# Kernel tuning notes

Hardware: AMD Instinct MI355X
Metric: run time of the kernel (lower is better)

The kernel has to match this reference:

```python
"""One inference step of a 4-layer hybrid streaming encoder trunk (Hymba-style parallel head groups).

Each layer: adaLN(c) -> RMSNorm -> single combined input projection whose columns are split into
  group A: HGRN2 gated linear recurrence with state expansion (8 heads, dk = dv = 128)
  group B: RetNet multi-scale retention with rotary positions (4 heads, dk = dv = 256)
both in chunkwise form (CHUNK = 64 positions per block, exact per-token causal), per-head RMSNorm + swish
output gate, concat -> single output projection -> adaLN-gated residual; then RMSNorm -> adaLN ->
squared-ReLU MLP (4*D_MODEL) -> adaLN-gated residual. Final RMSNorm.

Inputs:
  x_prompt  (BATCH, SEQ, D_MODEL)        first SEQ frames of new streams, positions 0..SEQ-1
  x_sample  (DEC_BATCH, DEC_SEQ, D_MODEL) next frames of running streams, positions PAST_LEN..PAST_LEN+DEC_SEQ-1
  state_hgrn (DEPTH, DEC_BATCH, H_A, HGRN_DK, HGRN_DV) carried HGRN2 matrix state of the sample streams
  state_ret  (DEPTH, DEC_BATCH, H_B, RET_DK, RET_DV)   carried retention matrix state of the sample streams
  c_prompt (BATCH, D_MODEL), c_sample (DEC_BATCH, D_MODEL) per-sequence conditioning vectors
  weights (stacked over DEPTH where per-layer; lb_logits shared across layers).
Outputs (tuple):
  y_prompt (BATCH, SEQ, D_MODEL), y_sample (DEC_BATCH, DEC_SEQ, D_MODEL),
  new_state_hgrn_prompt (DEPTH, BATCH, H_A, HGRN_DK, HGRN_DV), new_state_ret_prompt (DEPTH, BATCH, H_B, RET_DK, RET_DV),
  new_state_hgrn_sample (DEPTH, DEC_BATCH, H_A, HGRN_DK, HGRN_DV), new_state_ret_sample (DEPTH, DEC_BATCH, H_B, RET_DK, RET_DV)
"""
import jax, jax.numpy as jnp
from jax import lax

D_MODEL = 2048
BATCH = 1
SEQ = 8192
DEPTH = 4
DEC_BATCH = 8
DEC_SEQ = 64
PAST_LEN = 2048

CHUNK = 64
D_MIX = D_MODEL
D_A = D_MIX // 2
D_B = D_MIX - D_A
HGRN_DK = 128
H_A = D_A // HGRN_DK
HGRN_DV = D_A // H_A
H_B = 4
RET_DK = D_B // H_B
RET_DV = D_B // H_B
D_FF = 4 * D_MODEL
N_PROJ = 4 * D_A + 4 * D_B
N_MOD = 6
EPS = 1e-6
ROPE_BASE = 10000.0


def rms_norm(x, g):
    xf = x.astype(jnp.float32)
    y = xf * lax.rsqrt(jnp.mean(xf * xf, axis=-1, keepdims=True) + EPS)
    return y * g.astype(jnp.float32)


def to_chunks(t, c):
    b, l, h, d = t.shape
    return t.reshape(b, l // c, c, h, d).transpose(1, 0, 3, 2, 4)


def from_chunks(t):
    n, b, h, c, d = t.shape
    return t.transpose(1, 0, 3, 2, 4).reshape(b, n * c, h, d)


def rope(x, pos):
    half = x.shape[-1] // 2
    inv_freq = 1.0 / (ROPE_BASE ** jnp.linspace(0.0, 1.0, half, dtype=jnp.float32))
    ang = pos[:, None] * inv_freq[None, :]
    cos = jnp.cos(ang)[None, :, None, :]
    sin = jnp.sin(ang)[None, :, None, :]
    x1, x2 = x[..., :half], x[..., half:]
    return jnp.concatenate([x1 * cos - x2 * sin, x2 * cos + x1 * sin], axis=-1)


def hgrn2_chunkwise(q, k, v, log_f, s0):
    """S_t = diag(f_t) S_{t-1} + k_t v_t^T, o_t = S_t^T q_t; q,k,log_f (B,L,H,DK), v (B,L,H,DV), s0 (B,H,DK,DV)."""
    L = q.shape[1]
    c = min(CHUNK, L)
    mask = jnp.tril(jnp.ones((c, c), dtype=bool))
    xs = (to_chunks(q, c), to_chunks(k, c), to_chunks(v, c), to_chunks(log_f, c))

    def step(S, inp):
        qc, kc, vc, gc = inp
        b = jnp.cumsum(gc, axis=2)
        o_inter = jnp.einsum('bhtk,bhkv->bhtv', qc * jnp.exp(b), S)
        diff = b[:, :, :, None, :] - b[:, :, None, :, :]
        decay = jnp.exp(jnp.where(mask[None, None, :, :, None], diff, -jnp.inf))
        A = jnp.einsum('bhtk,bhsk,bhtsk->bhts', qc, kc, decay)
        o = o_inter + jnp.einsum('bhts,bhsv->bhtv', A, vc)
        b_last = b[:, :, -1:, :]
        S_new = jnp.exp(b_last[:, :, 0, :])[..., None] * S + jnp.einsum('bhsk,bhsv->bhkv', kc * jnp.exp(b_last - b), vc)
        return S_new, o

    s_final, o = lax.scan(step, s0.astype(jnp.float32), xs)
    return from_chunks(o), s_final


def retention_chunkwise(q, k, v, log_gamma, s0):
    """S_n = gamma_h S_{n-1} + k_n^T v_n, o_n = q_n S_n; q,k (B,L,H,DK), v (B,L,H,DV), s0 (B,H,DK,DV)."""
    L = q.shape[1]
    c = min(CHUNK, L)
    idx = jnp.arange(c, dtype=jnp.float32)
    lg = log_gamma[:, None, None]
    dmat = jnp.where(jnp.tril(jnp.ones((c, c), dtype=bool))[None],
                     jnp.exp((idx[:, None] - idx[None, :])[None] * lg), 0.0)
    xi = jnp.exp((idx + 1.0)[None, :] * log_gamma[:, None])[..., None]
    zeta = jnp.exp((c - 1.0 - idx)[None, :] * log_gamma[:, None])[..., None]
    g_c = jnp.exp(c * log_gamma)[:, None, None]
    xs = (to_chunks(q, c), to_chunks(k, c), to_chunks(v, c))

    def step(S, inp):
        qc, kc, vc = inp
        A = jnp.einsum('bhtk,bhsk->bhts', qc, kc) * dmat
        o = jnp.einsum('bhts,bhsv->bhtv', A, vc) + jnp.einsum('bhtk,bhkv->bhtv', qc, S) * xi
        S_new = g_c * S + jnp.einsum('bhsk,bhsv->bhkv', kc * zeta, vc)
        return S_new, o

    s_final, o = lax.scan(step, s0.astype(jnp.float32), xs)
    return from_chunks(o), s_final


def mixer(h, pos, s_a, s_b, lb, w_in, g_hn, g_rn, w_out, log_gamma):
    B, L, _ = h.shape
    proj = (h.astype(w_in.dtype) @ w_in).astype(jnp.float32)
    cuts = [D_A, 2 * D_A, 3 * D_A, 4 * D_A, 4 * D_A + D_B, 4 * D_A + 2 * D_B, 4 * D_A + 3 * D_B]
    qa, fa, ia, ga, qb, kb, vb, gb = jnp.split(proj, cuts, axis=-1)
    q_a = jax.nn.silu(qa.reshape(B, L, H_A, HGRN_DK))
    lb_h = lb.astype(jnp.float32).reshape(H_A, HGRN_DK)
    f = lb_h + (1.0 - lb_h) * jax.nn.sigmoid(fa.reshape(B, L, H_A, HGRN_DK))
    o_a, s_a_new = hgrn2_chunkwise(q_a, 1.0 - f, ia.reshape(B, L, H_A, HGRN_DV), jnp.log(f), s_a)
    o_a = rms_norm(o_a, g_hn.reshape(H_A, HGRN_DV)) * jax.nn.silu(ga.reshape(B, L, H_A, HGRN_DV))
    q_b = rope(qb.reshape(B, L, H_B, RET_DK), pos)
    k_b = rope(kb.reshape(B, L, H_B, RET_DK), pos) * (RET_DK ** -0.5)
    o_b, s_b_new = retention_chunkwise(q_b, k_b, vb.reshape(B, L, H_B, RET_DV), log_gamma, s_b)
    o_b = rms_norm(o_b, g_rn.reshape(H_B, RET_DV)) * jax.nn.silu(gb.reshape(B, L, H_B, RET_DV))
    o = jnp.concatenate([o_a.reshape(B, L, D_A), o_b.reshape(B, L, D_B)], axis=-1)
    return o.astype(w_out.dtype) @ w_out, s_a_new, s_b_new


def trunk(x, c, pos, s_a, s_b, lb_all, log_gamma, w_ada, b_ada, norm1_g, norm2_g, w_in,
          hgrn_norm_g, ret_norm_g, w_out, w_up, w_down, final_g):
    new_a, new_b = [], []
    c_act = jax.nn.silu(c.astype(jnp.float32))
    for l in range(DEPTH):
        mod = c_act @ w_ada[l].astype(jnp.float32) + b_ada[l].astype(jnp.float32)
        sh1, sc1, gt1, sh2, sc2, gt2 = [m[:, None, :] for m in jnp.split(mod, N_MOD, axis=-1)]
        h = rms_norm(x, norm1_g[l]) * (1.0 + sc1) + sh1
        o, sa, sb = mixer(h, pos, s_a[l], s_b[l], lb_all[l], w_in[l], hgrn_norm_g[l], ret_norm_g[l], w_out[l], log_gamma)
        x = (x.astype(jnp.float32) + gt1 * o.astype(jnp.float32)).astype(x.dtype)
        new_a.append(sa)
        new_b.append(sb)
        h = rms_norm(x, norm2_g[l]) * (1.0 + sc2) + sh2
        u = jnp.square(jax.nn.relu(h.astype(w_up.dtype) @ w_up[l]))
        y = u @ w_down[l]
        x = (x.astype(jnp.float32) + gt2 * y.astype(jnp.float32)).astype(x.dtype)
    y_out = rms_norm(x, final_g).astype(x.dtype)
    return y_out, jnp.stack(new_a, axis=0), jnp.stack(new_b, axis=0)


def setup_inputs(seed: int = 0) -> dict:
    key = jax.random.key(seed)
    ks = jax.random.split(key, 20)
    f32 = jnp.float32
    nrm = lambda k, shape, s: jax.random.normal(k, shape, f32) * s
    return {
        "x_prompt": nrm(ks[0], (BATCH, SEQ, D_MODEL), 1.0),
        "x_sample": nrm(ks[1], (DEC_BATCH, DEC_SEQ, D_MODEL), 1.0),
        "state_hgrn": nrm(ks[2], (DEPTH, DEC_BATCH, H_A, HGRN_DK, HGRN_DV), 0.5),
        "state_ret": nrm(ks[3], (DEPTH, DEC_BATCH, H_B, RET_DK, RET_DV), 0.5),
        "c_prompt": nrm(ks[4], (BATCH, D_MODEL), 1.0),
        "c_sample": nrm(ks[5], (DEC_BATCH, D_MODEL), 1.0),
        "lb_logits": nrm(ks[6], (DEPTH, D_A), 0.5),
        "w_ada": nrm(ks[7], (DEPTH, D_MODEL, N_MOD * D_MODEL), 0.5 * D_MODEL ** -0.5),
        "b_ada": nrm(ks[8], (DEPTH, N_MOD * D_MODEL), 0.02),
        "norm1_g": 1.0 + nrm(ks[9], (DEPTH, D_MODEL), 0.02),
        "norm2_g": 1.0 + nrm(ks[10], (DEPTH, D_MODEL), 0.02),
        "w_in": nrm(ks[11], (DEPTH, D_MODEL, N_PROJ), D_MODEL ** -0.5),
        "hgrn_norm_g": 1.0 + nrm(ks[12], (DEPTH, D_A), 0.02),
        "ret_norm_g": 1.0 + nrm(ks[13], (DEPTH, D_B), 0.02),
        "w_out": nrm(ks[14], (DEPTH, D_MIX, D_MODEL), D_MIX ** -0.5),
        "w_up": nrm(ks[15], (DEPTH, D_MODEL, D_FF), D_MODEL ** -0.5),
        "w_down": nrm(ks[16], (DEPTH, D_FF, D_MODEL), D_FF ** -0.5),
        "final_g": 1.0 + nrm(ks[17], (D_MODEL,), 0.02),
    }


def reference(x_prompt, x_sample, state_hgrn, state_ret, c_prompt, c_sample, lb_logits, w_ada, b_ada,
              norm1_g, norm2_g, w_in, hgrn_norm_g, ret_norm_g, w_out, w_up, w_down, final_g):
    p = jax.nn.softmax(lb_logits.astype(jnp.float32), axis=0)
    cs = jnp.cumsum(p, axis=0)
    lb_all = cs - cs[0:1]
    log_gamma = jnp.log1p(-jnp.exp2(-5.0 - jnp.arange(H_B, dtype=jnp.float32)))
    weights = (w_ada, b_ada, norm1_g, norm2_g, w_in, hgrn_norm_g, ret_norm_g, w_out, w_up, w_down, final_g)
    bp, lp = x_prompt.shape[0], x_prompt.shape[1]
    ls = x_sample.shape[1]
    pos_p = jnp.arange(lp, dtype=jnp.float32)
    pos_s = PAST_LEN + jnp.arange(ls, dtype=jnp.float32)
    zeros_a = jnp.zeros((DEPTH, bp, H_A, HGRN_DK, HGRN_DV), jnp.float32)
    zeros_b = jnp.zeros((DEPTH, bp, H_B, RET_DK, RET_DV), jnp.float32)
    y_prompt, sa_p, sb_p = trunk(x_prompt, c_prompt, pos_p, zeros_a, zeros_b, lb_all, log_gamma, *weights)
    y_sample, sa_s, sb_s = trunk(x_sample, c_sample, pos_s, state_hgrn, state_ret, lb_all, log_gamma, *weights)
    return (y_prompt, y_sample, sa_p, sb_p, sa_s, sb_s)
```

## Files before the change

### kernel.hip

```cpp
#include <hip/hip_runtime.h>
#include <cstdio>
#include <cstdint>
__device__ __forceinline__ int row_pos(int row) { return row < 8192 ? row : 2048 + ((row - 8192) & 63); }
__device__ __forceinline__ int row_seq(int row) { return row < 8192 ? 0 : 1 + ((row - 8192) >> 6); }
namespace pg8 {
#define PG8_LAS __attribute__((address_space(3)))
typedef unsigned short bf16_t;
typedef short bf16x8 __attribute__((ext_vector_type(8)));
typedef float f32x4 __attribute__((ext_vector_type(4)));
typedef unsigned u32x4 __attribute__((ext_vector_type(4)));
typedef unsigned u32x2 __attribute__((ext_vector_type(2)));
constexpr int BM = 256, BK = 64, HALF = 128, HTB = HALF * BK * 2  , STAGE_BYTES = 8 * HTB, NXCD = 8, WGM = 8;

__host__ __device__ __forceinline__ int lds_byte(int r, int c) { const int st = (r >> 4) * 2 + (c >> 5), rr = r & 15, cc = c & 31, ob = rr * 64 + cc * 2; return st * 1024 + (ob ^ (((ob >> 9) & 1) << 5)); }
__host__ __device__ __forceinline__ void stage_rc(int b, int& R, int& C) { const int st = b / 1024, sb = b % 1024, swz = sb ^ (((sb >> 9) & 1) << 5); R = (st >> 1) * 16 + swz / 64; C = (st & 1) * 32 + (swz % 64) / 2; }
__host__ __device__ __forceinline__ int perm32(int rho) { const int n = rho >> 4, i = rho & 15; return 8 * (i >> 2) + 4 * n + (i & 3); }

struct Unit { int pm, pn, kt0, nt, slab, qa, qh; };
struct Gemm { const bf16_t* A; const bf16_t* Bt; int M, N, K; };

struct StaticOrder {
    int nM, nN, nwg, G, c, ntk;
    __host__ __device__ void init(int M, int N, int K, int G_, int c_) { nM = M / BM; nN = N / BM; nwg = nM * nN; G = G_; c = c_; ntk = K / BK; }
    __host__ __device__ bool next(int i, Unit& u) const {
        const long L = (long)i * G + c; if (L >= nwg) return false;
        int wgid = (int)L; { const int q = nwg / NXCD, r = nwg % NXCD, xcd = wgid % NXCD, off = wgid / NXCD; wgid = (xcd < r ? xcd * (q + 1) : r * (q + 1) + (xcd - r) * q) + off; }
        const int nig = WGM * nN, gid = wgid / nig, fm = gid * WGM, gsz = (nM - fm) < WGM ? (nM - fm) : WGM;
        u.pm = fm + ((wgid % nig) % gsz); u.pn = (wgid % nig) / gsz; u.kt0 = 0; u.nt = ntk; u.slab = -1; u.qa = -1; u.qh = 0; return true;
    }
    __device__ __forceinline__ void a_ready(const Unit&) const {}
    __device__ __forceinline__ void done(const Unit&) const {}
};

struct ResidOrder {
    StaticOrder so; int G, c, nks, ntk, nsub, nmine;
    __host__ __device__ void init(int K, int nks_, int G_, int c_) { so.init(8192, 2048, K, G_, c_); G = G_; c = c_; nks = nks_; ntk = (K / BK) / nks; nsub = 16 * nks; nmine = c < nsub ? (nsub - c + G - 1) / G : 0; }
    __host__ __device__ bool next(int i, Unit& u) const {
        if (i < nmine) { const int s = c + i * G, su = s / nks, ks = s % nks; u.pm = 32 + (su >> 3); u.pn = su & 7; u.kt0 = ks * ntk; u.nt = ntk; u.slab = ks; u.qa = -1; u.qh = 0; return true; }
        return so.next(i - nmine, u);
    }
    __device__ __forceinline__ void a_ready(const Unit&) const {}
    __device__ __forceinline__ void done(const Unit&) const {}
};

struct QuarterOrder {
    int nN, G, c, ntk, nsub;
    __host__ __device__ void init(int N, int K, int G_, int c_) { nN = N / BM; G = G_; c = c_; ntk = K / BK; nsub = 2 * nN * 4; }
    __host__ __device__ bool next(int i, Unit& u) const {
        const int s = c + i * G; if (s >= nsub) return false;
        const int q = s / (2 * nN), t = s % (2 * nN);
        u.pm = 32 + t / nN; u.pn = t % nN; u.kt0 = 0; u.nt = ntk; u.slab = -1; u.qa = q >> 1; u.qh = q & 1; return true;
    }
    __device__ __forceinline__ void a_ready(const Unit&) const {}
    __device__ __forceinline__ void done(const Unit&) const {}
};

__device__ __forceinline__ unsigned cvt_pk_bf16(float lo, float hi) { unsigned r; asm volatile("v_cvt_pk_bf16_f32 %0, %1, %2" : "=v"(r) : "v"(lo), "v"(hi)); return r; }
__device__ __forceinline__ float fast_rcp(float x) { return __builtin_amdgcn_rcpf(x); }
__device__ __forceinline__ float silu_f(float x) { return x * fast_rcp(1.0f + __expf(-x)); }

struct EpiInProj {
    static constexpr bool PERM = true, AFTER_DRAIN = false;
    bf16_t* P; float* LF; const float* lb; const float* rc; const float* rs;
    __device__ __forceinline__ void operator()(const f32x4 (&acc)[2][2][4][2], const Unit& u, int wr, int wc, int fr, int fq) const {
        const int seg = u.pn >> 2;
        const int row0 = u.pm * BM + wr * 64 + fr;
        const int colg0 = u.pn * BM + wc * 32 + 8 * fq;
        if (seg == 4 || seg == 5) {
            const float ksc = (seg == 5) ? 0.0625f : 1.0f;
            const int j0 = wc * 32 + 8 * fq;
#pragma unroll
            for (int ai = 0; ai < 2; ++ai)
#pragma unroll
                for (int m = 0; m < 4; ++m) {
                    if (u.qa >= 0 && (ai != u.qa || (m >> 1) != u.qh)) continue;
                    const int row = row0 + ai * HALF + m * 16; const int pos = row_pos(row);
                    const f32x4 c0 = *(const f32x4*)(rc + (size_t)pos * 128 + j0), c1 = *(const f32x4*)(rc + (size_t)pos * 128 + j0 + 4);
                    const f32x4 s0 = *(const f32x4*)(rs + (size_t)pos * 128 + j0), s1 = *(const f32x4*)(rs + (size_t)pos * 128 + j0 + 4);
                    const f32x4 x1a = acc[ai][0][m][0], x1b = acc[ai][0][m][1], x2a = acc[ai][1][m][0], x2b = acc[ai][1][m][1];
                    const f32x4 o1a = (x1a * c0 - x2a * s0) * ksc, o1b = (x1b * c1 - x2b * s1) * ksc;
                    const f32x4 o2a = (x2a * c0 + x1a * s0) * ksc, o2b = (x2b * c1 + x1b * s1) * ksc;
                    bf16_t* rowp = P + (size_t)row * 8192 + colg0;
                    u32x4 w; w.x = cvt_pk_bf16(o1a[0], o1a[1]); w.y = cvt_pk_bf16(o1a[2], o1a[3]); w.z = cvt_pk_bf16(o1b[0], o1b[1]); w.w = cvt_pk_bf16(o1b[2], o1b[3]);
                    *(u32x4*)(rowp) = w;
                    w.x = cvt_pk_bf16(o2a[0], o2a[1]); w.y = cvt_pk_bf16(o2a[2], o2a[3]); w.z = cvt_pk_bf16(o2b[0], o2b[1]); w.w = cvt_pk_bf16(o2b[2], o2b[3]);
                    *(u32x4*)(rowp + HALF) = w;
                }
        } else if (seg == 1) {
#pragma unroll
            for (int bj = 0; bj < 2; ++bj) {
                const int cs = colg0 + bj * HALF - 1024;
                const f32x4 lb0 = *(const f32x4*)(lb + cs), lb1 = *(const f32x4*)(lb + cs + 4);
#pragma unroll
                for (int ai = 0; ai < 2; ++ai)
#pragma unroll
                    for (int m = 0; m < 4; ++m) {
                        if (u.qa >= 0 && (ai != u.qa || (m >> 1) != u.qh)) continue;
                        const int row = row0 + ai * HALF + m * 16;
                        f32x4 lf0, lf1, k0, k1;
#pragma unroll
                        for (int e = 0; e < 4; ++e) {
                            { const float x = acc[ai][bj][m][0][e], l = lb0[e]; const float sg = fast_rcp(1.0f + __expf(-x)), sn = fast_rcp(1.0f + __expf(x)); lf0[e] = __logf(l + (1.0f - l) * sg); k0[e] = (1.0f - l) * sn; }
                            { const float x = acc[ai][bj][m][1][e], l = lb1[e]; const float sg = fast_rcp(1.0f + __expf(-x)), sn = fast_rcp(1.0f + __expf(x)); lf1[e] = __logf(l + (1.0f - l) * sg); k1[e] = (1.0f - l) * sn; }
                        }
                        float* lfp = LF + (size_t)row * 1024 + cs; *(f32x4*)lfp = lf0; *(f32x4*)(lfp + 4) = lf1;
                        u32x4 w; w.x = cvt_pk_bf16(k0[0], k0[1]); w.y = cvt_pk_bf16(k0[2], k0[3]); w.z = cvt_pk_bf16(k1[0], k1[1]); w.w = cvt_pk_bf16(k1[2], k1[3]);
                        *(u32x4*)(P + (size_t)row * 8192 + colg0 + bj * HALF) = w;
                    }
            }
        } else {
            const bool act = (seg == 0 || seg == 3 || seg == 7);
#pragma unroll
            for (int ai = 0; ai < 2; ++ai)
#pragma unroll
                for (int m = 0; m < 4; ++m) { if (u.qa >= 0 && (ai != u.qa || (m >> 1) != u.qh)) continue;
                    bf16_t* rowp = P + (size_t)(row0 + ai * HALF + m * 16) * 8192 + colg0;
#pragma unroll
                    for (int bj = 0; bj < 2; ++bj) { f32x4 v0 = acc[ai][bj][m][0], v1 = acc[ai][bj][m][1];
                        if (act) {
#pragma unroll
                            for (int e = 0; e < 4; ++e) { v0[e] = silu_f(v0[e]); v1[e] = silu_f(v1[e]); } }
                        u32x4 w; w.x = cvt_pk_bf16(v0[0], v0[1]); w.y = cvt_pk_bf16(v0[2], v0[3]); w.z = cvt_pk_bf16(v1[0], v1[1]); w.w = cvt_pk_bf16(v1[2], v1[3]);
                        *(u32x4*)(rowp + bj * HALF) = w; } }
        }
    }
};
struct EpiRelu2 {
    static constexpr bool PERM = true, AFTER_DRAIN = false;
    bf16_t* O; int ldc;
    __device__ __forceinline__ void operator()(const f32x4 (&acc)[2][2][4][2], const Unit& u, int wr, int wc, int fr, int fq) const {
        const int row0 = u.pm * BM + wr * 64 + fr, col0 = u.pn * BM + wc * 32 + 8 * fq;
#pragma unroll
        for (int ai = 0; ai < 2; ++ai)
#pragma unroll
            for (int m = 0; m < 4; ++m) { if (u.qa >= 0 && (ai != u.qa || (m >> 1) != u.qh)) continue;
                bf16_t* rowp = O + (size_t)(row0 + ai * HALF + m * 16) * ldc + col0;
#pragma unroll
                for (int bj = 0; bj < 2; ++bj) { f32x4 v0 = acc[ai][bj][m][0], v1 = acc[ai][bj][m][1];
#pragma unroll
                    for (int e = 0; e < 4; ++e) { const float a = fmaxf(v0[e], 0.f), b = fmaxf(v1[e], 0.f); v0[e] = a * a; v1[e] = b * b; }
                    u32x4 w; w.x = cvt_pk_bf16(v0[0], v0[1]); w.y = cvt_pk_bf16(v0[2], v0[3]); w.z = cvt_pk_bf16(v1[0], v1[1]); w.w = cvt_pk_bf16(v1[2], v1[3]);
                    *(u32x4*)(rowp + bj * HALF) = w; } }
    }
};
struct EpiResid {
    static constexpr bool PERM = false, AFTER_DRAIN = false;
    float* X; const float* gate; float* slab;
    __device__ __forceinline__ void operator()(const f32x4 (&acc)[2][2][4][2], const Unit& u, int wr, int wc, int fr, int fq) const {
        const int row0 = u.pm * BM + wr * 64 + fr, col0 = u.pn * BM + wc * 32 + 4 * fq;
        if (u.slab >= 0) {
            float* sp = slab + ((size_t)u.slab * 512 + (row0 - 8192)) * 2048 + col0;
#pragma unroll
            for (int ai = 0; ai < 2; ++ai)
#pragma unroll
                for (int m = 0; m < 4; ++m) { float* rowp = sp + (size_t)(ai * HALF + m * 16) * 2048;
#pragma unroll
                    for (int bj = 0; bj < 2; ++bj)
#pragma unroll
                        for (int n = 0; n < 2; ++n) *(f32x4*)(rowp + bj * HALF + n * 16) = acc[ai][bj][m][n]; }
            return;
        }
        f32x4 gv[2][2];
#pragma unroll
        for (int bj = 0; bj < 2; ++bj)
#pragma unroll
            for (int n = 0; n < 2; ++n) gv[bj][n] = *(const f32x4*)(gate + col0 + bj * HALF + n * 16);
#pragma unroll
        for (int ai = 0; ai < 2; ++ai)
#pragma unroll
            for (int m = 0; m < 4; ++m) { float* rowp = X + (size_t)(row0 + ai * HALF + m * 16) * 2048 + col0;
#pragma unroll
                for (int bj = 0; bj < 2; ++bj)
#pragma unroll
                    for (int n = 0; n < 2; ++n) { const f32x4 xv = *(const f32x4*)(rowp + bj * HALF + n * 16); *(f32x4*)(rowp + bj * HALF + n * 16) = xv + gv[bj][n] * acc[ai][bj][m][n]; }
                asm volatile("" ::: "memory"); }
    }
};
template <class Epi, class Sched, bool ALIGN_EPI = false, bool SP2 = false, int QM = 0>
__device__ __forceinline__ void gemm_phase(PG8_LAS unsigned char* lds, const Gemm g, const Sched& S, const Epi& E) {
    int tid_l = threadIdx.x; asm volatile("" : "+v"(tid_l));
    const int tid = tid_l, wid = __builtin_amdgcn_readfirstlane(tid >> 6), lane = tid & 63, wr = wid >> 2, wc = wid & 3, fr = lane & 15, fq = lane >> 4;
    const int K = g.K;
    unsigned voffA[2], voffB[2];
#pragma unroll
    for (int i = 0; i < 2; ++i) { int R, C; stage_rc(tid * 16 + i * 8192, R, C); const int Rb = Epi::PERM ? ((R & ~31) + perm32(R & 31)) : R;
        voffA[i] = (unsigned)(R * K + C) * 2u; voffB[i] = (unsigned)(Rb * K + C) * 2u; }
    const size_t kstep = (size_t)(BK * 2);
    const size_t hstep = (size_t)HALF * K * 2;
    const size_t tstep = 2 * hstep;
    const unsigned ldsw = (unsigned)wid * 1024u;
    const int aoff = lds_byte(wr * 64 + fr, fq * 8), boff = lds_byte(wc * 32 + fr, fq * 8);
#define PG8_SA(b, h) (((b) * 2 + (h)) * HTB)
#define PG8_SB(b, h) ((4 + (b) * 2 + (h)) * HTB)
#define PG8_STAGE(bufoff, gbase, voff) do { _Pragma("unroll") for (int _i = 0; _i < 2; ++_i) \
        __builtin_amdgcn_global_load_lds((const unsigned*)((const char*)(gbase) + (voff)[_i]), (PG8_LAS unsigned*)(lds + (bufoff) + ldsw + _i * 8192), 16, 0, 0); } while (0)
#define PG8_LDA(dst, b, h) do { if (!QM || (h) == q_a) { _Pragma("unroll") for (int m = 0; m < 4; ++m) _Pragma("unroll") for (int k = 0; k < 2; ++k) dst[m][k] = *(const PG8_LAS bf16x8*)(lds + PG8_SA(b, h) + aoff + m * 2048 + k * 1024); } } while (0)
#define PG8_LDB(dst, b, h) do { _Pragma("unroll") for (int n = 0; n < 2; ++n) _Pragma("unroll") for (int k = 0; k < 2; ++k) dst[n][k] = *(const PG8_LAS bf16x8*)(lds + PG8_SB(b, h) + boff + n * 2048 + k * 1024); } while (0)
#define PG8_MMA(ai, bj, At, Bt) do { if (!QM || (ai) == q_a) { __builtin_amdgcn_s_setprio(1); _Pragma("unroll") for (int m = 0; m < 4; ++m) { if (!QM || (m >> 1) == q_h) { _Pragma("unroll") for (int n = 0; n < 2; ++n) _Pragma("unroll") for (int k = 0; k < 2; ++k) \
        acc[ai][bj][m][n] = __builtin_amdgcn_mfma_f32_16x16x32_bf16(Bt[n][k], At[m][k], acc[ai][bj][m][n], 0, 0, 0); } } __builtin_amdgcn_s_setprio(0); } } while (0)
#define PG8_WAIT_V(n) asm volatile("s_waitcnt vmcnt(" #n ")" ::: "memory")
#define PG8_WAIT_L(n) asm volatile("s_waitcnt lgkmcnt(" #n ")" ::: "memory")
#define PG8_BAR __builtin_amdgcn_s_barrier()
#define PG8_SCHED __builtin_amdgcn_sched_barrier(0)
    Unit cur, nxt; int ui = 0;
    if (!S.next(0, cur)) return;
    int q_a = cur.qa, q_h = cur.qh; (void)q_a; (void)q_h;
    f32x4 acc[2][2][4][2];
#pragma unroll
    for (int a = 0; a < 2; ++a)
#pragma unroll
        for (int b = 0; b < 2; ++b)
#pragma unroll
            for (int m = 0; m < 4; ++m)
#pragma unroll
                for (int n = 0; n < 2; ++n) acc[a][b][m][n] = (f32x4){0.f, 0.f, 0.f, 0.f};
    bf16x8 At[4][2], B0[2][2], B1[2][2];
    const char* cA = (const char*)g.A + (size_t)cur.pm * tstep + (size_t)cur.kt0 * kstep; const char* cB = (const char*)g.Bt + (size_t)cur.pn * tstep + (size_t)cur.kt0 * kstep;
    S.a_ready(cur);
    if constexpr (SP2) {
        PG8_STAGE(PG8_SB(0, 0), cB, voffB); PG8_STAGE(PG8_SB(0, 1), cB + hstep, voffB); PG8_STAGE(PG8_SA(0, 0), cA, voffA); PG8_STAGE(PG8_SA(0, 1), cA + hstep, voffA);
        if (wr == 1) PG8_BAR;
        PG8_WAIT_V(2); PG8_BAR;
        PG8_STAGE(PG8_SB(1, 0), cB + kstep, voffB); PG8_STAGE(PG8_SA(1, 0), cA + kstep, voffA); PG8_STAGE(PG8_SB(1, 1), cB + hstep + kstep, voffB);
        PG8_WAIT_V(6); PG8_BAR;
    } else {
        PG8_STAGE(PG8_SB(0, 0), cB, voffB); PG8_STAGE(PG8_SA(0, 0), cA, voffA); PG8_STAGE(PG8_SB(0, 1), cB + hstep, voffB); PG8_STAGE(PG8_SA(0, 1), cA + hstep, voffA);
        if (wr == 1) PG8_BAR;
        PG8_WAIT_V(4); PG8_BAR;
        PG8_STAGE(PG8_SB(1, 0), cB + kstep, voffB); PG8_STAGE(PG8_SA(1, 0), cA + kstep, voffA); PG8_STAGE(PG8_SB(1, 1), cB + hstep + kstep, voffB);
        PG8_WAIT_V(6); PG8_BAR;
    }
    for (;;) {
        const bool has_next = S.next(ui + 1, nxt);
        const char* nA = has_next ? (const char*)g.A + (size_t)nxt.pm * tstep + (size_t)nxt.kt0 * kstep : cA; const char* nB = has_next ? (const char*)g.Bt + (size_t)nxt.pn * tstep + (size_t)nxt.kt0 * kstep : cB;
        const int nt = cur.nt;
        for (int t = 0; t < nt; t += 2) {
            const bool last = (t == nt - 2);
            const char* a1 = cA + (size_t)(t + 1) * kstep;
            const char* a2 = last ? nA : cA + (size_t)(t + 2) * kstep; const char* b2 = last ? nB : cB + (size_t)(t + 2) * kstep;
            const char* a3 = a2 + kstep; const char* b3 = b2 + kstep;
            if (last && has_next) S.a_ready(nxt);
            if constexpr (SP2) {
            PG8_LDB(B0, 0, 0); PG8_LDB(B1, 0, 1); PG8_SCHED; PG8_LDA(At, 0, 0); PG8_STAGE(PG8_SA(1, 1), a1 + hstep, voffA);
            PG8_WAIT_V(8); PG8_WAIT_L(0); PG8_BAR; PG8_MMA(0, 0, At, B0); PG8_MMA(0, 1, At, B1); PG8_BAR; PG8_SCHED;
            PG8_LDA(At, 0, 1); PG8_STAGE(PG8_SB(0, 0), b2, voffB); PG8_STAGE(PG8_SB(0, 1), b2 + hstep, voffB); PG8_STAGE(PG8_SA(0, 0), a2, voffA);
            PG8_WAIT_V(8); PG8_WAIT_L(0); PG8_BAR; PG8_MMA(1, 0, At, B0); PG8_MMA(1, 1, At, B1); PG8_BAR; PG8_SCHED;
            PG8_LDB(B0, 1, 0); PG8_LDB(B1, 1, 1); PG8_SCHED; PG8_LDA(At, 1, 0); PG8_STAGE(PG8_SA(0, 1), a2 + hstep, voffA);
            PG8_WAIT_V(8); PG8_WAIT_L(0); PG8_BAR; PG8_MMA(0, 0, At, B0); PG8_MMA(0, 1, At, B1); PG8_BAR; PG8_SCHED;
            PG8_LDA(At, 1, 1); PG8_STAGE(PG8_SB(1, 0), b3, voffB); PG8_STAGE(PG8_SB(1, 1), b3 + hstep, voffB); PG8_STAGE(PG8_SA(1, 0), a3, voffA);
            PG8_WAIT_V(8); PG8_WAIT_L(0); PG8_BAR; PG8_MMA(1, 0, At, B0); PG8_MMA(1, 1, At, B1); PG8_BAR; PG8_SCHED;
            } else {
            PG8_LDB(B0, 0, 0); PG8_SCHED; PG8_LDA(At, 0, 0); PG8_STAGE(PG8_SA(1, 1), a1 + hstep, voffA);
            PG8_WAIT_L(8); PG8_BAR; PG8_WAIT_L(0); PG8_MMA(0, 0, At, B0); PG8_BAR; PG8_SCHED;
            PG8_LDB(B1, 0, 1); PG8_STAGE(PG8_SB(0, 0), b2, voffB);
            PG8_BAR; PG8_WAIT_L(0); PG8_MMA(0, 1, At, B1); PG8_BAR;
            PG8_LDA(At, 0, 1); PG8_STAGE(PG8_SA(0, 0), a2, voffA);
            PG8_BAR; PG8_WAIT_L(0); PG8_MMA(1, 0, At, B0); PG8_BAR; PG8_SCHED;
            PG8_STAGE(PG8_SB(0, 1), b2 + hstep, voffB);
            PG8_WAIT_V(6); PG8_BAR; PG8_MMA(1, 1, At, B1); PG8_BAR;
            PG8_LDB(B0, 1, 0); PG8_SCHED; PG8_LDA(At, 1, 0); PG8_STAGE(PG8_SA(0, 1), a2 + hstep, voffA);
            PG8_WAIT_L(8); PG8_BAR; PG8_WAIT_L(0); PG8_MMA(0, 0, At, B0); PG8_BAR; PG8_SCHED;
            PG8_LDB(B1, 1, 1); PG8_STAGE(PG8_SB(1, 0), b3, voffB);
            PG8_BAR; PG8_WAIT_L(0); PG8_MMA(0, 1, At, B1); PG8_BAR;
            PG8_LDA(At, 1, 1); PG8_STAGE(PG8_SA(1, 0), a3, voffA);
            PG8_BAR; PG8_WAIT_L(0); PG8_MMA(1, 0, At, B0); PG8_BAR; PG8_SCHED;
            PG8_STAGE(PG8_SB(1, 1), b3 + hstep, voffB);
            PG8_WAIT_V(6); PG8_BAR; PG8_MMA(1, 1, At, B1); PG8_BAR;
            }
        }
        if constexpr (ALIGN_EPI) { if (wr == 0) PG8_BAR; }
        if constexpr (!Epi::AFTER_DRAIN) { E(acc, cur, wr, wc, fr, fq); S.done(cur); }
        if (!has_next) break;
#pragma unroll
        for (int a = 0; a < 2; ++a)
#pragma unroll
            for (int b = 0; b < 2; ++b)
#pragma unroll
                for (int m = 0; m < 4; ++m)
#pragma unroll
                    for (int n = 0; n < 2; ++n) acc[a][b][m][n] = (f32x4){0.f, 0.f, 0.f, 0.f};
        cur = nxt; cA = nA; cB = nB; ++ui; q_a = cur.qa; q_h = cur.qh;
        if constexpr (ALIGN_EPI) { if (wr == 1) PG8_BAR; }
    }
    PG8_WAIT_V(0);
    if constexpr (!ALIGN_EPI) { if (wr == 0) PG8_BAR; }
    PG8_BAR;
    if constexpr (Epi::AFTER_DRAIN) { E.fused(acc, cur, wr, wc, fr, fq, lds, wid, lane); S.done(cur); }
#undef PG8_SA
#undef PG8_SB
#undef PG8_STAGE
#undef PG8_LDA
#undef PG8_LDB
#undef PG8_MMA
#undef PG8_WAIT_V
#undef PG8_WAIT_L
#undef PG8_BAR
#undef PG8_SCHED
}
}
constexpr int NWAVES = 8;
constexpr int DM = 2048, SEQ = 8192, DEPTH = 4, DECB = 8, DECS = 64, M = SEQ + DECB * DECS, NPROJ = 8192, DFF = 8192, NSEQ = 9, NMOD = 6 * DM;
constexpr int HA = 8, HB = 4;
constexpr float EPS = 1e-6f;
constexpr size_t OFF_SA_P = (size_t)M * DM, OFF_SB_P = OFF_SA_P + (size_t)DEPTH * HA * 128 * 128, OFF_SA_S = OFF_SB_P + (size_t)DEPTH * HB * 256 * 256,
                 OFF_SB_S = OFF_SA_S + (size_t)DEPTH * DECB * HA * 128 * 128, OUT_TOTAL = OFF_SB_S + (size_t)DEPTH * DECB * HB * 256 * 256;

constexpr size_t MiB = 1u << 20;
constexpr size_t WS_CTL = 0, CTL_ZERO_BYTES = 1 * MiB;
constexpr size_t WS_WIN = 2 * MiB;
constexpr size_t WS_WOUT = WS_WIN + 128 * MiB;
constexpr size_t WS_WUP = WS_WOUT + 32 * MiB;
constexpr size_t WS_WDN = WS_WUP + 128 * MiB;
constexpr size_t WS_X = WS_WDN + 128 * MiB;
constexpr size_t WS_H = WS_X + 68 * MiB;
constexpr size_t WS_P = WS_H + 34 * MiB;
constexpr size_t WS_LF = WS_P + 136 * MiB;
constexpr size_t WS_O = WS_LF + 34 * MiB;
constexpr size_t WS_U = WS_O + 34 * MiB;
constexpr size_t WS_MOD = WS_U + 136 * MiB;
constexpr size_t WS_LB = WS_MOD + 2 * MiB;
constexpr size_t WS_ROPE = WS_LB + 1 * MiB;
constexpr size_t WS_SLAB = WS_ROPE + 8 * MiB;
constexpr size_t WS_END = WS_SLAB + 64 * MiB;
constexpr int CW_Q0 = 64;
constexpr int CW_BAR = 4096;

constexpr int RING_OFF = 0, RING_BYTES = 131072;
constexpr int LDS_BYTES = 151552;
constexpr int MISC_OFF = 147456;

#define GAS __attribute__((address_space(1)))
#define LAS __attribute__((address_space(3)))
typedef unsigned short bf16;
typedef unsigned v4u __attribute__((ext_vector_type(4)));
typedef unsigned v2u __attribute__((ext_vector_type(2)));
typedef float f32x4 __attribute__((ext_vector_type(4)));
typedef short bf16x8 __attribute__((ext_vector_type(8)));
#define LDS_WAIT() asm volatile("s_waitcnt lgkmcnt(0)" ::: "memory")
#define VM_WAIT() asm volatile("s_waitcnt vmcnt(0)" ::: "memory")
__device__ __forceinline__ unsigned f2bf(float f) { unsigned u = __builtin_bit_cast(unsigned, f); return (u + 0x7fffu + ((u >> 16) & 1u)) >> 16; }
__device__ __forceinline__ unsigned pk2(float lo, float hi) { return pg8::cvt_pk_bf16(lo, hi); }
__device__ __forceinline__ float bf2f(unsigned short b) { return __builtin_bit_cast(float, ((unsigned)b) << 16); }
__device__ __forceinline__ float bflo(unsigned w) { return __builtin_bit_cast(float, w << 16); }
__device__ __forceinline__ float bfhi(unsigned w) { return __builtin_bit_cast(float, w & 0xffff0000u); }

#define XB_TMO      128
#define XB_XCNT(j)  (256  + 64 * (j))
#define XB_XSUB(j)  (1280 + 64 * (j))
#define XB_XGEN(j)  (2304 + 64 * (j))
#define XB_TOP      3328
#define XB_TOPGEN   3392
#define XCD_BAR_WORDS 3456
#define XB_SPIN_CAP (1u << 20)
__device__ __forceinline__ unsigned xb_ld(unsigned* p)              { return __hip_atomic_load(p, __ATOMIC_RELAXED, __HIP_MEMORY_SCOPE_AGENT); }
__device__ __forceinline__ unsigned xb_add(unsigned* p, unsigned v) { return __hip_atomic_fetch_add(p, v, __ATOMIC_RELAXED, __HIP_MEMORY_SCOPE_AGENT); }
__device__ __forceinline__ unsigned xb_xcc_id() { return (unsigned)__builtin_amdgcn_s_getreg((3 << 11) | 20) & 0xFu; }
#define XB_SPIN(cond, bar) do { unsigned _sp = 0; while (cond) { __builtin_amdgcn_s_sleep(1); \
    if ((++_sp & 255u) == 0u) { if (xb_ld(&(bar)[XB_TMO])) break; if (_sp > XB_SPIN_CAP) { atomicAdd(&(bar)[XB_TMO], 1u); break; } } } } while (0)
struct XcdBarrier { unsigned* bar; unsigned x; volatile LAS unsigned* st; };
__device__ __forceinline__ XcdBarrier xcd_barrier_post(unsigned* bar, volatile LAS unsigned* st) {
    XcdBarrier b; b.bar = bar; b.x = xb_xcc_id(); b.st = st;
    if (threadIdx.x == 0) (void)xb_add(&bar[XB_XCNT(b.x)], 1u);
    return b;
}
__device__ __forceinline__ void xcd_barrier_complete(unsigned* bar, unsigned x, unsigned& nloc, unsigned& nx) {
    const unsigned G = gridDim.x * gridDim.y * gridDim.z;
    unsigned sum, cnt, mine, sp = 0u;
    for (;;) {
        sum = 0u; cnt = 0u; mine = 0u;
#pragma unroll
        for (unsigned j = 0; j < 16; ++j) { const unsigned c = xb_ld(&bar[XB_XCNT(j)]); sum += c; cnt += (c > 0u) ? 1u : 0u; mine = (j == x) ? c : mine; }
        if (sum == G) break;
        __builtin_amdgcn_s_sleep(1);
        if ((++sp & 255u) == 0u) { if (xb_ld(&bar[XB_TMO])) break; if (sp > XB_SPIN_CAP) { atomicAdd(&bar[XB_TMO], 1u); break; } }
    }
    nloc = mine > 0u ? mine : 1u; nx = cnt > 0u ? cnt : 1u;
}
__device__ __forceinline__ void xcd_barrier(const XcdBarrier& b) {
    asm volatile("s_waitcnt vmcnt(0)" ::: "memory");
    __syncthreads();
    if (threadIdx.x == 0) {
        unsigned* bar = b.bar;
        __builtin_amdgcn_s_waitcnt(0);
        unsigned nloc = b.st[0], nx = b.st[1];
        if (nloc == 0u) { xcd_barrier_complete(bar, b.x, nloc, nx); b.st[0] = nloc; b.st[1] = nx; }
        const unsigned old = xb_add(&bar[XB_XSUB(b.x)], 1u);
        const unsigned gen = old / nloc;
        if (old + 1u == (gen + 1u) * nloc) {
            __builtin_amdgcn_fence(__ATOMIC_RELEASE, "agent");
            asm volatile("s_waitcnt vmcnt(0)" ::: "memory");
            const unsigned og = xb_add(&bar[XB_TOP], 1u);
            const unsigned tg = og / nx;
            if (og + 1u == (tg + 1u) * nx) xb_add(&bar[XB_TOPGEN], 1u);
            else XB_SPIN(xb_ld(&bar[XB_TOPGEN]) == tg, bar);
            __builtin_amdgcn_fence(__ATOMIC_ACQUIRE, "agent");
            xb_add(&bar[XB_XGEN(b.x)], 1u);
            asm volatile("s_waitcnt vmcnt(0)" ::: "memory");
        } else {
            XB_SPIN(xb_ld(&bar[XB_XGEN(b.x)]) == gen, bar);
            __builtin_amdgcn_fence(__ATOMIC_ACQUIRE, "agent");
            asm volatile("s_waitcnt vmcnt(0)" ::: "memory");
        }
    }
    __syncthreads();
}

struct Frame {
    LAS unsigned char* lds;
    unsigned* ctl;
    unsigned char* ws;
    int G, wg;
    const float *x_prompt, *x_sample, *state_hgrn, *state_ret, *c_prompt, *c_sample, *lb_logits, *w_ada, *b_ada, *norm1_g, *norm2_g, *w_in, *hgrn_g, *ret_g, *w_out, *w_up, *w_down, *final_g;
    float* out;
    bf16 *Win_t, *Wout_t, *Wup_t, *Wdn_t, *H, *P, *O, *U;
    float *X, *LF, *MOD, *LB, *RC, *RS;
};

__device__ __forceinline__ int ltid() { int t = threadIdx.x; asm volatile("" : "+v"(t)); return t; }
#define PHASE_IDS() const int tid = ltid(), lane = tid & 63, wave = __builtin_amdgcn_readfirstlane(tid >> 6); (void)lane; (void)wave
__device__ __forceinline__ float wave_sum(float v) {
#pragma unroll
    for (int o = 1; o < 64; o <<= 1) v += __shfl_xor(v, o);
    return v;
}
__device__ __forceinline__ void p0_transpose_item(const float* W, int K, int N, bf16* WT, LAS float* scr, int item, int lane) {
    const int nblk = N / 32, kb = item / nblk, nb = item % nblk, k0 = 64 * kb, n0 = 32 * nb;
#pragma unroll 8
    for (int i = 0; i < 32; ++i) { const int kk = 2 * i + (lane >> 5); scr[kk * 33 + (lane & 31)] = W[(size_t)(k0 + kk) * N + n0 + (lane & 31)]; }
    LDS_WAIT(); asm volatile("" ::: "memory");
    const int c = lane & 7;
#pragma unroll
    for (int j = 0; j < 4; ++j) { const int n = (lane >> 3) + 8 * j; const LAS float* s = scr + (8 * c) * 33 + n;
        v4u o; o.x = pk2(s[0 * 33], s[1 * 33]); o.y = pk2(s[2 * 33], s[3 * 33]); o.z = pk2(s[4 * 33], s[5 * 33]); o.w = pk2(s[6 * 33], s[7 * 33]);
        *(GAS v4u*)(WT + (size_t)(n0 + n) * K + k0 + 8 * c) = o; }
    LDS_WAIT(); asm volatile("" ::: "memory");
}
__device__ __forceinline__ void p0_mod_task(Frame& F, int task) {
    PHASE_IDS();
    const int l = task / 48, cb = task % 48;
    LAS float* cact = (LAS float*)(F.lds);
    LAS float* red = (LAS float*)(F.lds + 73728);
    for (int i = tid; i < NSEQ * DM; i += NWAVES * 64) { const int b = i / DM, k = i % DM; const float c = (b == 0) ? F.c_prompt[k] : F.c_sample[(b - 1) * DM + k]; cact[i] = c / (1.0f + __expf(-c)); }
    __syncthreads();
    const float* W = F.w_ada + (size_t)l * DM * NMOD + cb * 256 + 4 * lane;
    f32x4 acc[NSEQ];
#pragma unroll
    for (int b = 0; b < NSEQ; ++b) acc[b] = (f32x4){0.f, 0.f, 0.f, 0.f};
    const int kbeg = wave * 256;
#pragma unroll 2
    for (int k0 = kbeg; k0 < kbeg + 256; k0 += 4) {
        const f32x4 w0 = *(const f32x4*)(W + (size_t)(k0 + 0) * NMOD), w1 = *(const f32x4*)(W + (size_t)(k0 + 1) * NMOD), w2 = *(const f32x4*)(W + (size_t)(k0 + 2) * NMOD), w3 = *(const f32x4*)(W + (size_t)(k0 + 3) * NMOD);
#pragma unroll
        for (int b = 0; b < NSEQ; ++b) { const f32x4 c = *(const LAS f32x4*)(cact + b * DM + k0); acc[b] += w0 * c.x + w1 * c.y + w2 * c.z + w3 * c.w; }
    }
#pragma unroll
    for (int b = 0; b < NSEQ; ++b) *(LAS f32x4*)(red + (wave * NSEQ + b) * 256 + 4 * lane) = acc[b];
    __syncthreads();
    for (int o = tid; o < NSEQ * 256; o += NWAVES * 64) { const int b = o / 256, c = o % 256; float s = 0.f;
#pragma unroll
        for (int w = 0; w < 8; ++w) s += red[(w * NSEQ + b) * 256 + c];
        F.MOD[(size_t)(b * DEPTH + l) * NMOD + cb * 256 + c] = s + F.b_ada[(size_t)l * NMOD + cb * 256 + c]; }
    __syncthreads();
}
__device__ __forceinline__ void sincos_acc(float angf, float& sn, float& cs) {
    const double a = (double)angf;
    const double q = __builtin_rint(a * 0.63661977236758134308);
    double r = __builtin_fma(-q, 1.57079632679489655800, a); r = __builtin_fma(-q, 6.12323399573676603587e-17, r);
    const double r2 = r * r;
    double sp = 1.0 / 6227020800.0; sp = sp * r2 - 1.0 / 39916800.0; sp = sp * r2 + 1.0 / 362880.0; sp = sp * r2 - 1.0 / 5040.0; sp = sp * r2 + 1.0 / 120.0; sp = sp * r2 - 1.0 / 6.0; sp = sp * r2 * r + r;
    double cp = 1.0 / 479001600.0; cp = cp * r2 - 1.0 / 3628800.0; cp = cp * r2 + 1.0 / 40320.0; cp = cp * r2 - 1.0 / 720.0; cp = cp * r2 + 1.0 / 24.0; cp = cp * r2 - 0.5; cp = cp * r2 + 1.0;
    const int qi = ((int)q) & 3;
    const double s = (qi == 0) ? sp : (qi == 1) ? cp : (qi == 2) ? -sp : -cp;
    const double c = (qi == 0) ? cp : (qi == 1) ? -sp : (qi == 2) ? -cp : sp;
    sn = (float)s; cs = (float)c;
}
__device__ __forceinline__ void p0_prologue(Frame& F, int qslot) {
    PHASE_IDS();
    const int gt = F.wg * (NWAVES * 64) + tid, NGT = F.G * NWAVES * 64;
    for (int c = gt; c < 1024; c += NGT) {
        const float a0 = F.lb_logits[c], a1 = F.lb_logits[1024 + c], a2 = F.lb_logits[2048 + c], a3 = F.lb_logits[3072 + c];
        const float mx = fmaxf(fmaxf(a0, a1), fmaxf(a2, a3));
        const float e0 = expf(a0 - mx), e1 = expf(a1 - mx), e2 = expf(a2 - mx), e3 = expf(a3 - mx), inv = 1.0f / (e0 + e1 + e2 + e3);
        F.LB[c] = 0.f; F.LB[1024 + c] = e1 * inv; F.LB[2048 + c] = (e1 + e2) * inv; F.LB[3072 + c] = (e1 + e2 + e3) * inv;
    }
    for (int i = gt; i < SEQ * 128; i += NGT) {
        const int pos = i >> 7, j = i & 127;
        const float t = (float)j * (1.0f / 127.0f);
        const float invf = (float)(1.0 / exp((double)t * 9.21034037197618271));
        const float ang = (float)pos * invf;
        float sn, cs; sincos_acc(ang, sn, cs);
        F.RC[i] = cs; F.RS[i] = sn;
    }
    { const f32x4* s0 = (const f32x4*)F.x_prompt; const f32x4* s1 = (const f32x4*)F.x_sample; f32x4* d = (f32x4*)F.X;
      const int n0 = SEQ * DM / 4, n1 = DECB * DECS * DM / 4;
      for (int i = gt; i < n0; i += NGT) d[i] = s0[i];
      for (int i = gt; i < n1; i += NGT) d[n0 + i] = s1[i]; }
    for (int task = F.wg; task < DEPTH * 48; task += F.G) p0_mod_task(F, task);
    LAS float* scr = (LAS float*)(F.lds + wave * 16384);
    constexpr int I_IN = (DM / 64) * (NPROJ / 32), I_OUT = (DM / 64) * (DM / 32), I_UP = (DM / 64) * (DFF / 32), I_DN = (DFF / 64) * (DM / 32);
    constexpr int I_LAYER = I_IN + I_OUT + I_UP + I_DN, NITEMS = DEPTH * I_LAYER;
    for (;;) {
        int base = 0; if (lane == 0) base = (int)atomicAdd(F.ctl + CW_Q0 + 64 * qslot, 8u);
        base = __builtin_amdgcn_readfirstlane(base);
        if (base >= NITEMS) break;
        for (int it = base; it < base + 8 && it < NITEMS; ++it) {
            const int l = it / I_LAYER; int r = it % I_LAYER;
            if (r < I_IN) { p0_transpose_item(F.w_in + (size_t)l * DM * NPROJ, DM, NPROJ, F.Win_t + (size_t)l * NPROJ * DM, scr, r, lane); continue; } r -= I_IN;
            if (r < I_OUT) { p0_transpose_item(F.w_out + (size_t)l * DM * DM, DM, DM, F.Wout_t + (size_t)l * DM * DM, scr, r, lane); continue; } r -= I_OUT;
            if (r < I_UP) { p0_transpose_item(F.w_up + (size_t)l * DM * DFF, DM, DFF, F.Wup_t + (size_t)l * DFF * DM, scr, r, lane); continue; } r -= I_UP;
            p0_transpose_item(F.w_down + (size_t)l * DFF * DM, DFF, DM, F.Wdn_t + (size_t)l * DM * DFF, scr, r, lane);
        }
    }
}
template <bool FINAL>
__device__ __forceinline__ void norm_rows(Frame& F, const float* g, int l, int which_sh  , int nslab, int slab_l, int slab_which) {
    PHASE_IDS();
    const int gw = F.wg * NWAVES + wave, NGW = F.G * NWAVES;
    for (int m = gw; m < SEQ; m += NGW) {
        const f32x4* xr = (const f32x4*)(F.X + (size_t)m * DM) + lane;
        f32x4 v[8]; float ss = 0.f;
#pragma unroll
        for (int j = 0; j < 8; ++j) { v[j] = xr[64 * j]; ss += (v[j].x * v[j].x + v[j].y * v[j].y) + (v[j].z * v[j].z + v[j].w * v[j].w); }
        const float rstd = 1.0f / sqrtf(wave_sum(ss) * (1.0f / DM) + EPS);
        const f32x4* gp = (const f32x4*)g + lane;
        if (FINAL) { f32x4* o = (f32x4*)(F.out + (size_t)m * DM) + lane;
#pragma unroll
            for (int j = 0; j < 8; ++j) o[64 * j] = v[j] * rstd * gp[64 * j];
        } else {
            const float* mod = F.MOD + (size_t)l * NMOD;
            const f32x4* shp = (const f32x4*)(mod + which_sh * DM) + lane; const f32x4* scp = (const f32x4*)(mod + (which_sh + 1) * DM) + lane;
            v2u* o8 = (v2u*)(F.H + (size_t)m * DM) + lane;
#pragma unroll
            for (int j = 0; j < 8; ++j) { const f32x4 gg = gp[64 * j], sh = shp[64 * j], sc = scp[64 * j];
                const f32x4 h = v[j] * rstd * gg * (sc + 1.0f) + sh;
                v2u w; w.x = pk2(h.x, h.y); w.y = pk2(h.z, h.w); o8[64 * j] = w; }
        }
    }
    LAS float* red = (LAS float*)F.lds;
    for (int r = F.wg; r < DECB * DECS; r += F.G) {
        const int m = SEQ + r, idx = 64 * wave + lane, sq = 1 + (r >> 6);
        f32x4 v = *((const f32x4*)(F.X + (size_t)m * DM) + idx);
        if (nslab > 0) {
            const f32x4* sp = (const f32x4*)((const float*)(F.ws + WS_SLAB) + (size_t)r * DM) + idx;
            f32x4 a = (f32x4){0.f, 0.f, 0.f, 0.f};
            if (nslab == 16) {
#pragma unroll
                for (int s = 0; s < 16; ++s) a += sp[(size_t)s * (512 * DM / 4)];
            } else {
#pragma unroll
                for (int s = 0; s < 8; ++s) a += sp[(size_t)s * (512 * DM / 4)];
            }
            const f32x4 gv = *((const f32x4*)(F.MOD + (size_t)(sq * DEPTH + slab_l) * NMOD + slab_which * DM) + idx);
            v += gv * a;
            *((f32x4*)(F.X + (size_t)m * DM) + idx) = v;
        }
        const float ss = wave_sum((v.x * v.x + v.y * v.y) + (v.z * v.z + v.w * v.w));
        __syncthreads();
        if (lane == 0) red[wave] = ss;
        __syncthreads();
        float tot = 0.f;
#pragma unroll
        for (int w = 0; w < 8; ++w) tot += red[w];
        const float rstd = 1.0f / sqrtf(tot * (1.0f / DM) + EPS);
        const f32x4 gg = *((const f32x4*)g + idx);
        if (FINAL) { *((f32x4*)(F.out + (size_t)m * DM) + idx) = v * rstd * gg; }
        else {
            const float* mod = F.MOD + (size_t)(sq * DEPTH + l) * NMOD;
            const f32x4 sh = *((const f32x4*)(mod + which_sh * DM) + idx), sc = *((const f32x4*)(mod + (which_sh + 1) * DM) + idx);
            const f32x4 h = v * rstd * gg * (sc + 1.0f) + sh;
            v2u w; w.x = pk2(h.x, h.y); w.y = pk2(h.z, h.w); *((v2u*)(F.H + (size_t)m * DM) + idx) = w;
        }
    }
    __syncthreads();
}
constexpr int NSG = 40;
constexpr size_t WS_UA = WS_END;
constexpr size_t WS_DGA = WS_UA + 20 * MiB;
constexpr size_t WS_SSA = WS_DGA + 1 * MiB;
constexpr size_t WS_UB = WS_SSA + 20 * MiB;
constexpr size_t WS_SSB = WS_UB + 40 * MiB;
constexpr size_t WS_END2 = WS_SSB + 20 * MiB;

constexpr int MX_KHT = 0, MX_VT = 18432, MX_QT = 36864, MX_KT = 54272, MX_QH = 71680, MX_A = 89088, MX_EDEC = 98304, MX_RED = 98816, MX_B = 100864, MX_QTOT = 133632  ;
constexpr int RX_Q = 0, RX_K = 33792, RX_VT = 67584, RX_A = 104448, RX_RED = 113664;
constexpr float LOG2E = 1.4426950408889634f;

__device__ __forceinline__ bf16x8 ldfrag(LAS unsigned char* base, int ld_bytes, int row, int kbyte) { return *(const LAS bf16x8*)(base + row * ld_bytes + kbyte); }
__device__ __forceinline__ int tr_off(int row, int tokpair) { return row * 144 + ((((tokpair >> 2) ^ (row >> 3)) & 7) << 4) + ((tokpair & 3) << 2); }
__device__ __forceinline__ bf16x8 tr_frag(LAS unsigned char* base, int row, int chunk) { return *(const LAS bf16x8*)(base + row * 144 + (((chunk ^ (row >> 3)) & 7) << 4)); }
__device__ __forceinline__ float gamma_log2(int h) { return log2f(1.0f - exp2f(-5.0f - (float)h)); }
__device__ __forceinline__ int sg_row0(int sg) { return sg < 32 ? sg * 256 : SEQ + 64 * (sg - 32); }
__device__ __forceinline__ int sg_nch(int sg) { return sg < 32 ? 4 : 1; }

template <bool IS_RET>
__device__ __forceinline__ void p1_unit(Frame& F, int l, int sg, int h, int quad) {
    PHASE_IDS();
    const int g4 = lane >> 4, l16 = lane & 15;
    const int row0 = sg_row0(sg), nch = sg_nch(sg);
    const int kb = quad >> 1, vb = quad & 1;
    const int ck = IS_RET ? 5120 + h * 256 + 128 * kb : 1024 + h * 128;
    const int cv = IS_RET ? 6144 + h * 256 + 128 * vb : 2048 + h * 128;
    LAS unsigned char* L = F.lds;
    LAS float* Bs = (LAS float*)(L + MX_B); LAS float* Qtot = (LAS float*)(L + MX_QTOT); LAS float* Edec = (LAS float*)(L + MX_EDEC);
    const float lg2 = gamma_log2(h);
    f32x4 S[8];
#pragma unroll
    for (int kt = 0; kt < 8; ++kt) S[kt] = (f32x4){0.f, 0.f, 0.f, 0.f};
    float sumb = 0.f;
    for (int c = 0; c < nch; ++c) {
        const int rowc = row0 + 64 * c;
        if (!IS_RET) {
            const int k = tid & 127, tq = tid >> 7;
            float* lfp = F.LF + (size_t)(rowc + 16 * tq) * 1024 + h * 128 + k;
            float pv[16];
#pragma unroll
            for (int i = 0; i < 16; ++i) pv[i] = lfp[(size_t)i * 1024];
#pragma unroll
            for (int i = 1; i < 16; ++i) pv[i] += pv[i - 1];
            Qtot[tq * 128 + k] = pv[15];
            __syncthreads();
            float off = 0.f;
#pragma unroll
            for (int q = 0; q < 3; ++q) off += (q < tq) ? Qtot[q * 128 + k] : 0.f;
#pragma unroll
            for (int i = 0; i < 16; ++i) { const float b = pv[i] + off; lfp[(size_t)i * 1024] = b; Bs[(16 * tq + i) * 128 + k] = b; }
            __syncthreads();
            if (tid < 128) sumb += Bs[63 * 128 + tid];
        }
        {
            const int tp = tid >> 4, kc = tid & 15, ra = rowc + 2 * tp;
            const v4u ka = *(const v4u*)(F.P + (size_t)ra * 8192 + ck + 8 * kc), kbv = *(const v4u*)(F.P + (size_t)(ra + 1) * 8192 + ck + 8 * kc);
            const v4u va = *(const v4u*)(F.P + (size_t)ra * 8192 + cv + 8 * kc), vbv = *(const v4u*)(F.P + (size_t)(ra + 1) * 8192 + cv + 8 * kc);
            float fa[8], fb[8];
            if (IS_RET) {
                const float za = exp2f(lg2 * (float)(63 - 2 * tp)), zb = exp2f(lg2 * (float)(62 - 2 * tp));
#pragma unroll
                for (int i = 0; i < 8; ++i) { fa[i] = za; fb[i] = zb; }
                if (tid < 128) Edec[tid] = exp2f(lg2 * 64.0f);
            } else {
#pragma unroll
                for (int i = 0; i < 8; ++i) { const float bt = Bs[63 * 128 + 8 * kc + i]; fa[i] = exp2f((bt - Bs[(2 * tp) * 128 + 8 * kc + i]) * LOG2E); fb[i] = exp2f((bt - Bs[(2 * tp + 1) * 128 + 8 * kc + i]) * LOG2E);
                    if (tp == 0) Edec[8 * kc + i] = exp2f(bt * LOG2E); }
            }
#pragma unroll
            for (int i = 0; i < 8; ++i) {
                const unsigned wa = ka[i >> 1], wb = kbv[i >> 1];
                const float xa = (i & 1) ? bfhi(wa) : bflo(wa), xb = (i & 1) ? bfhi(wb) : bflo(wb);
                *(LAS unsigned*)(L + MX_KHT + tr_off(8 * kc + i, tp)) = pk2(xa * fa[i], xb * fb[i]);
                const unsigned ua = va[i >> 1], ub = vbv[i >> 1];
                const unsigned lo = (i & 1) ? (ua >> 16) : (ua & 0xffffu), hi = (i & 1) ? (ub >> 16) : (ub & 0xffffu);
                *(LAS unsigned*)(L + MX_VT + tr_off(8 * kc + i, tp)) = lo | (hi << 16);
            }
        }
        __syncthreads();
        {
            bf16x8 Y[2];
#pragma unroll
            for (int ss = 0; ss < 2; ++ss) Y[ss] = tr_frag(L + MX_VT, 16 * wave + l16, 4 * ss + g4);
#pragma unroll
            for (int kt = 0; kt < 8; ++kt) {
                const f32x4 d = *(const LAS f32x4*)(Edec + 16 * kt + 4 * g4);
                S[kt] = S[kt] * d;
#pragma unroll
                for (int ss = 0; ss < 2; ++ss) { const bf16x8 X = tr_frag(L + MX_KHT, 16 * kt + l16, 4 * ss + g4); S[kt] = __builtin_amdgcn_mfma_f32_16x16x32_bf16(X, Y[ss], S[kt], 0, 0, 0); }
            }
        }
        __syncthreads();
    }
    if (IS_RET) {
        float* U = (float*)(F.ws + WS_UB) + ((size_t)(sg * HB + h) * 256 + 128 * vb + 16 * wave + l16) * 256 + 128 * kb + 4 * g4;
#pragma unroll
        for (int kt = 0; kt < 8; ++kt) *(f32x4*)(U + 16 * kt) = S[kt];
    } else {
        float* U = (float*)(F.ws + WS_UA) + ((size_t)(sg * HA + h) * 128 + 16 * wave + l16) * 128 + 4 * g4;
#pragma unroll
        for (int kt = 0; kt < 8; ++kt) *(f32x4*)(U + 16 * kt) = S[kt];
        if (tid < 128) ((float*)(F.ws + WS_DGA))[(size_t)(sg * HA + h) * 128 + tid] = exp2f(sumb * LOG2E);
    }
    __syncthreads();
}
__device__ __forceinline__ void mix1_phase(Frame& F, int l) {
    for (int u = F.wg; u < 960; u += F.G) {
        bool is_ret; int sg, h, quad = 0;
        if (u < 256) { is_ret = false; sg = u >> 3; h = u & 7; }
        else if (u < 768) { const int r = u - 256; is_ret = true; sg = r >> 4; h = (r >> 2) & 3; quad = r & 3; }
        else if (u < 832) { const int r = u - 768; is_ret = false; sg = 32 + (r >> 3); h = r & 7; }
        else { const int r = u - 832; is_ret = true; sg = 32 + (r >> 4); h = (r >> 2) & 3; quad = r & 3; }
        if (is_ret) p1_unit<true>(F, l, sg, h, quad); else p1_unit<false>(F, l, sg, h, quad);
    }
}

__device__ __forceinline__ void mix2_phase(Frame& F, int l) {
    PHASE_IDS();
    const int gt = F.wg * (NWAVES * 64) + tid, NGT = F.G * NWAVES * 64;
    constexpr int IA = 128 * 32, IB = 256 * 64, PER_SEQ = HA * IA + HB * IB;
    for (int it = gt; it < NSEQ * PER_SEQ; it += NGT) {
        const int seq = it / PER_SEQ; int r = it % PER_SEQ;
        const int ng = seq == 0 ? 32 : 1, sg0 = seq == 0 ? 0 : 31 + seq;
        if (r < HA * IA) {
            const int h = r / IA, v = (r % IA) >> 5, k4 = r & 31;
            f32x4 s = (f32x4){0.f, 0.f, 0.f, 0.f};
            if (seq > 0) { const float* s0 = F.state_hgrn + ((size_t)((l * DECB + (seq - 1)) * HA + h) * 128) * 128;
#pragma unroll
                for (int e = 0; e < 4; ++e) s[e] = s0[(size_t)(4 * k4 + e) * 128 + v]; }
            for (int g = 0; g < ng; ++g) {
                const size_t ub = (size_t)((sg0 + g) * HA + h);
                *(f32x4*)((float*)(F.ws + WS_SSA) + (ub * 128 + v) * 128 + 4 * k4) = s;
                const f32x4 u = *(const f32x4*)((const float*)(F.ws + WS_UA) + (ub * 128 + v) * 128 + 4 * k4);
                const f32x4 d = *(const f32x4*)((const float*)(F.ws + WS_DGA) + ub * 128 + 4 * k4);
                s = d * s + u;
            }
            float* dst = F.out + (seq == 0 ? OFF_SA_P + ((size_t)(l * HA + h) * 128) * 128 : OFF_SA_S + ((size_t)((l * DECB + (seq - 1)) * HA + h) * 128) * 128);
#pragma unroll
            for (int e = 0; e < 4; ++e) dst[(size_t)(4 * k4 + e) * 128 + v] = s[e];
        } else {
            r -= HA * IA;
            const int h = r / IB, v = (r % IB) >> 6, k4 = r & 63;
            const float lg2 = gamma_log2(h); const float gd = exp2f(lg2 * (seq == 0 ? 256.0f : 64.0f));
            f32x4 s = (f32x4){0.f, 0.f, 0.f, 0.f};
            if (seq > 0) { const float* s0 = F.state_ret + ((size_t)((l * DECB + (seq - 1)) * HB + h) * 256) * 256;
#pragma unroll
                for (int e = 0; e < 4; ++e) s[e] = s0[(size_t)(4 * k4 + e) * 256 + v]; }
            for (int g = 0; g < ng; ++g) {
                const size_t ub = (size_t)((sg0 + g) * HB + h);
                v2u w; w.x = pk2(s[0], s[1]); w.y = pk2(s[2], s[3]);
                *(v2u*)((bf16*)(F.ws + WS_SSB) + (ub * 256 + v) * 256 + 4 * k4) = w;
                const f32x4 u = *(const f32x4*)((const float*)(F.ws + WS_UB) + (ub * 256 + v) * 256 + 4 * k4);
                s = s * gd + u;
            }
            float* dst = F.out + (seq == 0 ? OFF_SB_P + ((size_t)(l * HB + h) * 256) * 256 : OFF_SB_S + ((size_t)((l * DECB + (seq - 1)) * HB + h) * 256) * 256);
#pragma unroll
            for (int e = 0; e < 4; ++e) dst[(size_t)(4 * k4 + e) * 256 + v] = s[e];
        }
    }
}
typedef short bf16x4 __attribute__((ext_vector_type(4)));
__device__ __forceinline__ float clampf(float x, float lo, float hi) { return fminf(fmaxf(x, lo), hi); }
__device__ __forceinline__ void p3_hgrn_unit(Frame& F, int l, int sg, int h) {
    PHASE_IDS();
    const int g4 = lane >> 4, l16 = lane & 15;
    const int row0 = sg_row0(sg), nch = sg_nch(sg);
    LAS unsigned char* L = F.lds;
    LAS float* Edec = (LAS float*)(L + MX_EDEC); LAS float* Red = (LAS float*)(L + MX_RED);
    f32x4 S[8];
    { const float* ss = (const float*)(F.ws + WS_SSA) + ((size_t)(sg * HA + h) * 128 + 16 * wave + l16) * 128 + 4 * g4;
#pragma unroll
      for (int kt = 0; kt < 8; ++kt) S[kt] = *(const f32x4*)(ss + 16 * kt); }
    const f32x4 gn4 = *(const f32x4*)(F.hgrn_g + l * 1024 + h * 128 + 16 * wave + 4 * g4);
    for (int c = 0; c < nch; ++c) {
        const int rowc = row0 + 64 * c;
        {
            const int tp = tid >> 4, kc = tid & 15, ra = rowc + 2 * tp;
            const bf16* pa = F.P + (size_t)ra * 8192 + h * 128 + 8 * kc; const bf16* pb = pa + 8192;
            const v4u qa = *(const v4u*)pa, qb = *(const v4u*)pb, ka = *(const v4u*)(pa + 1024), kb = *(const v4u*)(pb + 1024), va = *(const v4u*)(pa + 2048), vb = *(const v4u*)(pb + 2048);
            const float* la = F.LF + (size_t)ra * 1024 + h * 128 + 8 * kc;
            const float* lr = F.LF + (size_t)(rowc + 31) * 1024 + h * 128 + 8 * kc; const float* lt = F.LF + (size_t)(rowc + 63) * 1024 + h * 128 + 8 * kc;
            const f32x4 ba0 = *(const f32x4*)la, ba1 = *(const f32x4*)(la + 4), bb0 = *(const f32x4*)(la + 1024), bb1 = *(const f32x4*)(la + 1028);
            const f32x4 br0 = *(const f32x4*)lr, br1 = *(const f32x4*)(lr + 4), bt0 = *(const f32x4*)lt, bt1 = *(const f32x4*)(lt + 4);
            unsigned qta[4], qtb[4], kta[4], ktb[4], qha[4], qhb[4];
            float pqa = 0.f, pqb = 0.f, pka = 0.f, pkb = 0.f, pha = 0.f, phb = 0.f;
#pragma unroll
            for (int i = 0; i < 8; ++i) {
                const float bref = (i < 4) ? br0[i & 3] : br1[i & 3], btot = (i < 4) ? bt0[i & 3] : bt1[i & 3];
                const float ba = (i < 4) ? ba0[i & 3] : ba1[i & 3], bb = (i < 4) ? bb0[i & 3] : bb1[i & 3];
                const float e1a = exp2f(clampf((ba - bref) * LOG2E, -115.f, 115.f)), e1b = exp2f(clampf((bb - bref) * LOG2E, -115.f, 115.f));
                const float e2a = __builtin_amdgcn_rcpf(e1a), e2b = __builtin_amdgcn_rcpf(e1b);
                const float eref = exp2f(bref * LOG2E), etr = exp2f((btot - bref) * LOG2E);
                const unsigned wqa = qa[i >> 1], wqb = qb[i >> 1], wka = ka[i >> 1], wkb = kb[i >> 1];
                const float xqa = (i & 1) ? bfhi(wqa) : bflo(wqa), xqb = (i & 1) ? bfhi(wqb) : bflo(wqb), xka = (i & 1) ? bfhi(wka) : bflo(wka), xkb = (i & 1) ? bfhi(wkb) : bflo(wkb);
                const float tqa = xqa * e1a, tqb = xqb * e1b, tka = xka * e2a, tkb = xkb * e2b;
                const float hqa = tqa * eref, hqb = tqb * eref;
                *(LAS unsigned*)(L + MX_KHT + tr_off(8 * kc + i, tp)) = pk2(tka * etr, tkb * etr);
                const unsigned ua = va[i >> 1], ub = vb[i >> 1];
                const unsigned lo = (i & 1) ? (ua >> 16) : (ua & 0xffffu), hi = (i & 1) ? (ub >> 16) : (ub & 0xffffu);
                *(LAS unsigned*)(L + MX_VT + tr_off(8 * kc + i, tp)) = lo | (hi << 16);
                if (tp == 0) Edec[8 * kc + i] = exp2f(btot * LOG2E);
                if (i & 1) { qta[i >> 1] = pk2(pqa, tqa); qtb[i >> 1] = pk2(pqb, tqb); kta[i >> 1] = pk2(pka, tka); ktb[i >> 1] = pk2(pkb, tkb); qha[i >> 1] = pk2(pha, hqa); qhb[i >> 1] = pk2(phb, hqb); }
                else { pqa = tqa; pqb = tqb; pka = tka; pkb = tkb; pha = hqa; phb = hqb; }
            }
            const int oa = (2 * tp) * 272 + 16 * kc, ob = oa + 272;
            *(LAS v4u*)(L + MX_QT + oa) = (v4u){qta[0], qta[1], qta[2], qta[3]}; *(LAS v4u*)(L + MX_QT + ob) = (v4u){qtb[0], qtb[1], qtb[2], qtb[3]};
            *(LAS v4u*)(L + MX_KT + oa) = (v4u){kta[0], kta[1], kta[2], kta[3]}; *(LAS v4u*)(L + MX_KT + ob) = (v4u){ktb[0], ktb[1], ktb[2], ktb[3]};
            *(LAS v4u*)(L + MX_QH + oa) = (v4u){qha[0], qha[1], qha[2], qha[3]}; *(LAS v4u*)(L + MX_QH + ob) = (v4u){qhb[0], qhb[1], qhb[2], qhb[3]};
        }
        __syncthreads();
        {
            const int jt = wave >> 1;
#pragma unroll
            for (int ii = 0; ii < 2; ++ii) {
                const int it = 2 * (wave & 1) + ii;
                f32x4 a = (f32x4){0.f, 0.f, 0.f, 0.f};
                if (it <= jt) {
#pragma unroll
                    for (int kk = 0; kk < 4; ++kk) a = __builtin_amdgcn_mfma_f32_16x16x32_bf16(ldfrag(L + MX_KT, 272, 16 * it + l16, 64 * kk + 16 * g4), ldfrag(L + MX_QT, 272, 16 * jt + l16, 64 * kk + 16 * g4), a, 0, 0, 0);
                }
                const int t = 16 * jt + l16, s0 = 16 * it + 4 * g4;
                v2u w; w.x = pk2(s0 <= t ? a[0] : 0.f, s0 + 1 <= t ? a[1] : 0.f); w.y = pk2(s0 + 2 <= t ? a[2] : 0.f, s0 + 3 <= t ? a[3] : 0.f);
                if (it > jt) { w.x = 0u; w.y = 0u; }
                *(LAS v2u*)(L + MX_A + t * 144 + s0 * 2) = w;
            }
        }
        f32x4 o[4];
#pragma unroll
        for (int j = 0; j < 4; ++j) o[j] = (f32x4){0.f, 0.f, 0.f, 0.f};
#pragma unroll
        for (int kk = 0; kk < 4; ++kk) {
            const f32x4 s0 = S[2 * kk], s1 = S[2 * kk + 1];
            const v4u xw = (v4u){pk2(s0[0], s0[1]), pk2(s0[2], s0[3]), pk2(s1[0], s1[1]), pk2(s1[2], s1[3])};
            const bf16x8 X = __builtin_bit_cast(bf16x8, xw);
#pragma unroll
            for (int j = 0; j < 4; ++j) {
                const LAS unsigned char* qp = L + MX_QH + (16 * j + l16) * 272 + 64 * kk + 8 * g4;
                const bf16x4 y0 = *(const LAS bf16x4*)qp, y1 = *(const LAS bf16x4*)(qp + 32);
                const bf16x8 Y = __builtin_shufflevector(y0, y1, 0, 1, 2, 3, 4, 5, 6, 7);
                o[j] = __builtin_amdgcn_mfma_f32_16x16x32_bf16(X, Y, o[j], 0, 0, 0);
            }
        }
        __syncthreads();
        {
            bf16x8 Yv[2];
#pragma unroll
            for (int ss = 0; ss < 2; ++ss) Yv[ss] = tr_frag(L + MX_VT, 16 * wave + l16, 4 * ss + g4);
#pragma unroll
            for (int ss = 0; ss < 2; ++ss)
#pragma unroll
                for (int j = 0; j < 4; ++j) { if (ss == 1 && j < 2) continue;
                    o[j] = __builtin_amdgcn_mfma_f32_16x16x32_bf16(Yv[ss], ldfrag(L + MX_A, 144, 16 * j + l16, 64 * ss + 16 * g4), o[j], 0, 0, 0); }
            if (c + 1 < nch) {
#pragma unroll
                for (int kt = 0; kt < 8; ++kt) {
                    S[kt] = S[kt] * *(const LAS f32x4*)(Edec + 16 * kt + 4 * g4);
#pragma unroll
                    for (int ss = 0; ss < 2; ++ss) S[kt] = __builtin_amdgcn_mfma_f32_16x16x32_bf16(tr_frag(L + MX_KHT, 16 * kt + l16, 4 * ss + g4), Yv[ss], S[kt], 0, 0, 0);
                }
            }
        }
#pragma unroll
        for (int j = 0; j < 4; ++j) { float q = (o[j][0] * o[j][0] + o[j][1] * o[j][1]) + (o[j][2] * o[j][2] + o[j][3] * o[j][3]); q += __shfl_xor(q, 16); q += __shfl_xor(q, 32); if (g4 == 0) Red[wave * 64 + 16 * j + l16] = q; }
        __syncthreads();
#pragma unroll
        for (int j = 0; j < 4; ++j) {
            float tot = 0.f;
#pragma unroll
            for (int w = 0; w < 8; ++w) tot += Red[w * 64 + 16 * j + l16];
            const float rstd = 1.0f / sqrtf(tot * (1.0f / 128.0f) + EPS);
            const size_t row = rowc + 16 * j + l16;
            const v2u gw = *(const v2u*)(F.P + row * 8192 + 3072 + h * 128 + 16 * wave + 4 * g4);
            const f32x4 r = o[j] * rstd * gn4;
            v2u w; w.x = pk2(r[0] * bflo(gw.x), r[1] * bfhi(gw.x)); w.y = pk2(r[2] * bflo(gw.y), r[3] * bfhi(gw.y));
            *(v2u*)(F.O + row * 2048 + h * 128 + 16 * wave + 4 * g4) = w;
        }
        __syncthreads();
    }
}
__device__ __forceinline__ void p3_ret_unit(Frame& F, int l, int sg, int jc, int h) {
    PHASE_IDS();
    const int g4 = lane >> 4, l16 = lane & 15;
    const int rowg = sg_row0(sg), rowq = rowg + 64 * jc;
    LAS unsigned char* L = F.lds;
    LAS float* Red = (LAS float*)(L + RX_RED);
    const float lg2 = gamma_log2(h);
    const int tp = tid >> 4, kc = tid & 15;
    {
        const bf16* pa = F.P + (size_t)(rowq + 2 * tp) * 8192 + 4096 + h * 256 + 8 * kc; const bf16* pb = pa + 8192;
        const v4u a0 = *(const v4u*)pa, a1 = *(const v4u*)(pa + 128), b0 = *(const v4u*)pb, b1 = *(const v4u*)(pb + 128);
        const int oa = (2 * tp) * 528 + 16 * kc;
        *(LAS v4u*)(L + RX_Q + oa) = a0; *(LAS v4u*)(L + RX_Q + oa + 256) = a1; *(LAS v4u*)(L + RX_Q + oa + 528) = b0; *(LAS v4u*)(L + RX_Q + oa + 528 + 256) = b1;
    }
    f32x4 acc[2][4];
#pragma unroll
    for (int vt = 0; vt < 2; ++vt)
#pragma unroll
        for (int j = 0; j < 4; ++j) acc[vt][j] = (f32x4){0.f, 0.f, 0.f, 0.f};
    __syncthreads();
    {
        const bf16* sp = (const bf16*)(F.ws + WS_SSB) + ((size_t)(sg * HB + h) * 256 + 32 * wave + l16) * 256 + 8 * g4;
#pragma unroll
        for (int vt = 0; vt < 2; ++vt) {
            bf16x8 X[8];
#pragma unroll
            for (int kk = 0; kk < 8; ++kk) X[kk] = *(const bf16x8*)(sp + (size_t)vt * 16 * 256 + 32 * kk);
#pragma unroll
            for (int kk = 0; kk < 8; ++kk)
#pragma unroll
                for (int j = 0; j < 4; ++j) acc[vt][j] = __builtin_amdgcn_mfma_f32_16x16x32_bf16(X[kk], ldfrag(L + RX_Q, 528, 16 * j + l16, 64 * kk + 16 * g4), acc[vt][j], 0, 0, 0);
        }
#pragma unroll
        for (int j = 0; j < 4; ++j) { const float xi = exp2f(lg2 * (float)(64 * jc + 16 * j + l16 + 1)); acc[0][j] = acc[0][j] * xi; acc[1][j] = acc[1][j] * xi; }
    }
    for (int jp = 0; jp <= jc; ++jp) {
        __syncthreads();
        {
            const bf16* pa = F.P + (size_t)(rowg + 64 * jp + 2 * tp) * 8192 + 5120 + h * 256 + 8 * kc; const bf16* pb = pa + 8192;
            const v4u a0 = *(const v4u*)pa, a1 = *(const v4u*)(pa + 128), b0 = *(const v4u*)pb, b1 = *(const v4u*)(pb + 128);
            const v4u va0 = *(const v4u*)(pa + 1024), va1 = *(const v4u*)(pa + 1024 + 128), vb0 = *(const v4u*)(pb + 1024), vb1 = *(const v4u*)(pb + 1024 + 128);
            const int oa = (2 * tp) * 528 + 16 * kc;
            *(LAS v4u*)(L + RX_K + oa) = a0; *(LAS v4u*)(L + RX_K + oa + 256) = a1; *(LAS v4u*)(L + RX_K + oa + 528) = b0; *(LAS v4u*)(L + RX_K + oa + 528 + 256) = b1;
#pragma unroll
            for (int i = 0; i < 8; ++i) {
                { const unsigned ua = va0[i >> 1], ub = vb0[i >> 1]; const unsigned lo = (i & 1) ? (ua >> 16) : (ua & 0xffffu), hi = (i & 1) ? (ub >> 16) : (ub & 0xffffu);
                  *(LAS unsigned*)(L + RX_VT + tr_off(8 * kc + i, tp)) = lo | (hi << 16); }
                { const unsigned ua = va1[i >> 1], ub = vb1[i >> 1]; const unsigned lo = (i & 1) ? (ua >> 16) : (ua & 0xffffu), hi = (i & 1) ? (ub >> 16) : (ub & 0xffffu);
                  *(LAS unsigned*)(L + RX_VT + tr_off(128 + 8 * kc + i, tp)) = lo | (hi << 16); }
            }
        }
        __syncthreads();
        {
            const int jt = wave >> 1; const bool diag = (jp == jc);
#pragma unroll
            for (int ii = 0; ii < 2; ++ii) {
                const int it = 2 * (wave & 1) + ii;
                f32x4 a = (f32x4){0.f, 0.f, 0.f, 0.f};
                const bool live = !(diag && it > jt);
                if (live) {
#pragma unroll
                    for (int kk = 0; kk < 8; ++kk) a = __builtin_amdgcn_mfma_f32_16x16x32_bf16(ldfrag(L + RX_K, 528, 16 * it + l16, 64 * kk + 16 * g4), ldfrag(L + RX_Q, 528, 16 * jt + l16, 64 * kk + 16 * g4), a, 0, 0, 0);
                }
                const int t = 16 * jt + l16, s0 = 16 * it + 4 * g4; const int dd = 64 * (jc - jp) + t - s0;
                float e[4];
#pragma unroll
                for (int r = 0; r < 4; ++r) { const float dec = exp2f(lg2 * (float)(dd - r)); e[r] = (!diag || s0 + r <= t) ? a[r] * dec : 0.f; }
                v2u w; w.x = pk2(e[0], e[1]); w.y = pk2(e[2], e[3]);
                if (!live) { w.x = 0u; w.y = 0u; }
                *(LAS v2u*)(L + RX_A + t * 144 + s0 * 2) = w;
            }
        }
        __syncthreads();
#pragma unroll
        for (int ss = 0; ss < 2; ++ss)
#pragma unroll
            for (int vt = 0; vt < 2; ++vt) { const bf16x8 X = tr_frag(L + RX_VT, 32 * wave + 16 * vt + l16, 4 * ss + g4);
#pragma unroll
                for (int j = 0; j < 4; ++j) acc[vt][j] = __builtin_amdgcn_mfma_f32_16x16x32_bf16(X, ldfrag(L + RX_A, 144, 16 * j + l16, 64 * ss + 16 * g4), acc[vt][j], 0, 0, 0); }
    }
#pragma unroll
    for (int j = 0; j < 4; ++j) { float q = 0.f;
#pragma unroll
        for (int vt = 0; vt < 2; ++vt) q += (acc[vt][j][0] * acc[vt][j][0] + acc[vt][j][1] * acc[vt][j][1]) + (acc[vt][j][2] * acc[vt][j][2] + acc[vt][j][3] * acc[vt][j][3]);
        q += __shfl_xor(q, 16); q += __shfl_xor(q, 32); if (g4 == 0) Red[wave * 64 + 16 * j + l16] = q; }
    __syncthreads();
#pragma unroll
    for (int j = 0; j < 4; ++j) {
        float tot = 0.f;
#pragma unroll
        for (int w = 0; w < 8; ++w) tot += Red[w * 64 + 16 * j + l16];
        const float rstd = 1.0f / sqrtf(tot * (1.0f / 256.0f) + EPS);
        const size_t row = rowq + 16 * j + l16;
#pragma unroll
        for (int vt = 0; vt < 2; ++vt) {
            const int vc = h * 256 + 32 * wave + 16 * vt + 4 * g4;
            const v2u gw = *(const v2u*)(F.P + row * 8192 + 7168 + vc);
            const f32x4 r = acc[vt][j] * rstd * *(const f32x4*)(F.ret_g + l * 1024 + vc);
            v2u w; w.x = pk2(r[0] * bflo(gw.x), r[1] * bfhi(gw.x)); w.y = pk2(r[2] * bflo(gw.y), r[3] * bfhi(gw.y));
            *(v2u*)(F.O + row * 2048 + 1024 + vc) = w;
        }
    }
    __syncthreads();
}
__device__ __forceinline__ void mix3_phase(Frame& F, int l) {
    for (int vw = F.wg; vw < 256; vw += F.G) {
        for (int q = 0; q < 2; ++q) {
            if (q == 1 && vw >= 64) break;
            const int sg = q == 0 ? (vw >> 3) : 32 + (vw >> 3);
            p3_hgrn_unit(F, l, sg, vw & 7);
        }
        for (int q = 0; q < 3; ++q) {
            int sg, jc, h;
            if (q < 2) { h = vw & 3; sg = (vw >> 2) & 31; const int half = vw >> 7; jc = q == 0 ? (half ? 2 : 3) : (half ? 1 : 0); }
            else { if (vw < 64 || vw >= 96) break; sg = 32 + ((vw - 64) >> 2); jc = 0; h = (vw - 64) & 3; }
            p3_ret_unit(F, l, sg, jc, h);
        }
    }
}
constexpr int PH_PRO = 0, PH_PER_LAYER = 9, PH_FINAL = 1 + DEPTH * PH_PER_LAYER, N_PHASES = PH_FINAL + 1;
struct Args { const float* in[18]; float* out; unsigned char* ws; int ph_lo, ph_hi; };
__global__ void __launch_bounds__(NWAVES * 64, 2) fwd(Args args) {
    extern __shared__ __attribute__((aligned(16))) unsigned char lds[];
    Frame F;
    F.lds = (LAS unsigned char*)lds;
    F.G = gridDim.x; F.wg = blockIdx.x;
    unsigned char* ws = args.ws;
    F.ctl = (unsigned*)(ws + WS_CTL); F.ws = ws;
    F.x_prompt = args.in[0]; F.x_sample = args.in[1]; F.state_hgrn = args.in[2]; F.state_ret = args.in[3]; F.c_prompt = args.in[4]; F.c_sample = args.in[5];
    F.lb_logits = args.in[6]; F.w_ada = args.in[7]; F.b_ada = args.in[8]; F.norm1_g = args.in[9]; F.norm2_g = args.in[10]; F.w_in = args.in[11];
    F.hgrn_g = args.in[12]; F.ret_g = args.in[13]; F.w_out = args.in[14]; F.w_up = args.in[15]; F.w_down = args.in[16]; F.final_g = args.in[17];
    F.out = args.out;
    F.Win_t = (bf16*)(ws + WS_WIN); F.Wout_t = (bf16*)(ws + WS_WOUT); F.Wup_t = (bf16*)(ws + WS_WUP); F.Wdn_t = (bf16*)(ws + WS_WDN);
    F.X = (float*)(ws + WS_X); F.H = (bf16*)(ws + WS_H); F.P = (bf16*)(ws + WS_P); F.LF = (float*)(ws + WS_LF); F.O = (bf16*)(ws + WS_O); F.U = (bf16*)(ws + WS_U);
    F.MOD = (float*)(ws + WS_MOD); F.LB = (float*)(ws + WS_LB); F.RC = (float*)(ws + WS_ROPE); F.RS = F.RC + SEQ * 128;
    volatile LAS unsigned* MISC = (volatile LAS unsigned*)(F.lds + MISC_OFF);
    if (threadIdx.x < 64) MISC[threadIdx.x] = 0u;
    __syncthreads();
    const int lo = args.ph_lo, hi = args.ph_hi;
    XcdBarrier bar; bar.bar = F.ctl + CW_BAR; bar.x = 0; bar.st = MISC + 8;
    if (hi - lo > 1) bar = xcd_barrier_post(F.ctl + CW_BAR, MISC + 8);
#define IN(k) (lo <= (k) && (k) < hi)
#define SEAM(k) do { if (IN(k) && IN((k) + 1)) xcd_barrier(bar); } while (0)

    if (IN(PH_PRO)) {
#ifndef SKIP_PRO
 p0_prologue(F, 0);
#endif
#ifdef PROBE_PRO
 __syncthreads(); p0_prologue(F, 1);
#endif
 } SEAM(PH_PRO);
    for (int l = 0; l < DEPTH; ++l) {
        const int pb = 1 + l * PH_PER_LAYER;
        if (IN(pb + 0)) {
#ifndef SKIP_NORM
 norm_rows<false>(F, F.norm1_g + l * DM, l, 0, l > 0 ? 16 : 0, l - 1, 5);
#endif
 } SEAM(pb + 0);
        if (IN(pb + 1)) {
            pg8::Gemm g{F.H, F.Win_t + (size_t)l * NPROJ * DM, M, NPROJ, DM};
            pg8::EpiInProj E{F.P, F.LF, F.LB + l * 1024, F.RC, F.RS};
            { pg8::StaticOrder S; S.init(SEQ, NPROJ, DM, F.G, F.wg); pg8::gemm_phase<pg8::EpiInProj, pg8::StaticOrder, true, true, 0>(F.lds + RING_OFF, g, S, E); }
            { pg8::QuarterOrder S; S.init(NPROJ, DM, F.G, F.wg); pg8::gemm_phase<pg8::EpiInProj, pg8::QuarterOrder, true, true, 1>(F.lds + RING_OFF, g, S, E); }
        } SEAM(pb + 1);
        if (IN(pb + 2)) { mix1_phase(F, l); } SEAM(pb + 2);
        if (IN(pb + 3)) { mix2_phase(F, l); } SEAM(pb + 3);
#ifdef PROBE_MIX2
        mix2_phase(F, l); xcd_barrier(bar);
#endif
        if (IN(pb + 4)) { mix3_phase(F, l); } SEAM(pb + 4);
#ifdef PROBE_MIX3
        mix3_phase(F, l); xcd_barrier(bar);
#endif
        if (IN(pb + 5)) {
            pg8::Gemm g{F.O, F.Wout_t + (size_t)l * DM * DM, M, DM, DM}; pg8::ResidOrder S; S.init(DM, 8, F.G, F.wg);
            pg8::EpiResid E{F.X, F.MOD + (size_t)l * NMOD + 2 * DM, (float*)(F.ws + WS_SLAB)};
#ifndef SKIP_G2
            pg8::gemm_phase<pg8::EpiResid, pg8::ResidOrder, true, true>(F.lds + RING_OFF, g, S, E);
#endif
        } SEAM(pb + 5);
        if (IN(pb + 6)) {
#ifndef SKIP_NORM
 norm_rows<false>(F, F.norm2_g + l * DM, l, 3, 8, l, 2);
#endif
 } SEAM(pb + 6);
        if (IN(pb + 7)) {
            pg8::Gemm g{F.H, F.Wup_t + (size_t)l * DFF * DM, M, DFF, DM};
            pg8::EpiRelu2 E{F.U, DFF};
            { pg8::StaticOrder S; S.init(SEQ, DFF, DM, F.G, F.wg); pg8::gemm_phase<pg8::EpiRelu2, pg8::StaticOrder, true, true, 0>(F.lds + RING_OFF, g, S, E); }
            { pg8::QuarterOrder S; S.init(DFF, DM, F.G, F.wg); pg8::gemm_phase<pg8::EpiRelu2, pg8::QuarterOrder, true, true, 1>(F.lds + RING_OFF, g, S, E); }
        } SEAM(pb + 7);
        if (IN(pb + 8)) {
            pg8::Gemm g{F.U, F.Wdn_t + (size_t)l * DM * DFF, M, DM, DFF}; pg8::ResidOrder S; S.init(DFF, 16, F.G, F.wg);
            pg8::EpiResid E{F.X, F.MOD + (size_t)l * NMOD + 5 * DM, (float*)(F.ws + WS_SLAB)};
#ifndef SKIP_G4
            pg8::gemm_phase<pg8::EpiResid, pg8::ResidOrder, true, true>(F.lds + RING_OFF, g, S, E);
#endif
#ifdef PROBE_DOWN
            { xcd_barrier(bar); pg8::EpiResid E2{(float*)(F.ws + WS_P), F.MOD + (size_t)l * NMOD + 5 * DM, (float*)(F.ws + WS_SLAB)}; pg8::gemm_phase<pg8::EpiResid, pg8::ResidOrder, true, true>(F.lds + RING_OFF, g, S, E2); }
#endif
        } SEAM(pb + 8);
    }
    if (IN(PH_FINAL)) {
#ifndef SKIP_NORM
 norm_rows<true>(F, F.final_g, DEPTH - 1, 0, 16, DEPTH - 1, 5);
#endif
 }
#undef IN
#undef SEAM
}

#ifndef MK_ONE_LAUNCH
#define MK_ONE_LAUNCH 1
#endif
extern "C" void kernel_launch(void* const* d_in, const int* in_sizes, int n_in, void* d_out, int out_size, void* d_ws, size_t ws_size, hipStream_t stream) {
    static int grid = 0;
    if (grid == 0) {
        if (n_in != 18 || (size_t)out_size != OUT_TOTAL || ws_size < WS_END2) { fprintf(stderr, "kernel_launch: unexpected shapes: n_in %d out %d ws %zu (need %zu)\n", n_in, out_size, ws_size, (size_t)WS_END2); grid = -1; return; }
        int dev = 0, cus = 0, per_cu = 0;
        if (hipGetDevice(&dev) != hipSuccess || hipDeviceGetAttribute(&cus, hipDeviceAttributeMultiprocessorCount, dev) != hipSuccess) { grid = -1; return; }
        if (hipFuncSetAttribute((const void*)fwd, hipFuncAttributeMaxDynamicSharedMemorySize, LDS_BYTES) != hipSuccess) { fprintf(stderr, "kernel_launch: hipFuncSetAttribute failed\n"); grid = -1; return; }
        if (hipOccupancyMaxActiveBlocksPerMultiprocessor(&per_cu, (const void*)fwd, NWAVES * 64, LDS_BYTES) != hipSuccess || per_cu < 1)
            fprintf(stderr, "kernel_launch: note: occupancy query reports %d workgroups per CU\n", per_cu);
        (void)hipGetLastError();
        grid = cus;
    }
    if (grid < 0) return;
    if (hipMemsetAsync((char*)d_ws + WS_CTL, 0, CTL_ZERO_BYTES, stream) != hipSuccess) { fprintf(stderr, "kernel_launch: memset failed\n"); return; }
    Args a{};
    for (int i = 0; i < 18; ++i) a.in[i] = (const float*)d_in[i];
    a.out = (float*)d_out; a.ws = (unsigned char*)d_ws;
#if MK_ONE_LAUNCH
    a.ph_lo = 0; a.ph_hi = N_PHASES;
    hipLaunchKernelGGL(fwd, dim3(grid), dim3(NWAVES * 64), LDS_BYTES, stream, a);
#else
    for (int ph = 0; ph < N_PHASES; ++ph) {
        a.ph_lo = ph; a.ph_hi = ph + 1;
        hipLaunchKernelGGL(fwd, dim3(grid), dim3(NWAVES * 64), LDS_BYTES, stream, a);
    }
#endif
    const hipError_t le = hipPeekAtLastError();
    if (le != hipSuccess) fprintf(stderr, "kernel_launch: launch failed: %s\n", hipGetErrorName(le));
}
```

Baseline: 5.194 ms.

## Fuse decay prefix-sum into in-proj epilogue, prefetch chunk loads, drop quarter-tile GEMM passes

The in-projection epilogue now computes the per-chunk cumulative log-forget sums with 16-lane shuffle scans, so mix phase 1 no longer rescans LF through LDS with extra barriers. The mix phases gain register double-buffering, loading the next chunk's K/V/Q and log-decay values while the current chunk is computed. The retention unit drops a barrier pair per step, and the state scans batch eight global loads before the dependent update chain. The in-proj and up-proj GEMMs cover all M rows in one StaticOrder pass instead of a separate quarter-tile pass for the decode rows, trading some tile padding for less scheduling overhead.

```diff
diff --git a/kernel.hip b/kernel.hip
--- a/kernel.hip
+++ b/kernel.hip
@@ -43,6 +43,9 @@
     __device__ __forceinline__ void done(const Unit&) const {}
 };
 
+struct SameTileOrder : StaticOrder {
+    __host__ __device__ bool next(int i, Unit& u) const { const bool ok = StaticOrder::next(i, u); u.slab = u.pm * 64 + u.pn; u.pm = 0; u.pn = 0; return ok; }
+};
 struct QuarterOrder {
     int nN, G, c, ntk, nsub;
     __host__ __device__ void init(int N, int K, int G_, int c_) { nN = N / BM; G = G_; c = c_; ntk = K / BK; nsub = 2 * nN * 4; }
@@ -88,26 +91,34 @@
                 }
         } else if (seg == 1) {
 #pragma unroll
-            for (int bj = 0; bj < 2; ++bj) {
-                const int cs = colg0 + bj * HALF - 1024;
-                const f32x4 lb0 = *(const f32x4*)(lb + cs), lb1 = *(const f32x4*)(lb + cs + 4);
-#pragma unroll
-                for (int ai = 0; ai < 2; ++ai)
-#pragma unroll
-                    for (int m = 0; m < 4; ++m) {
-                        if (u.qa >= 0 && (ai != u.qa || (m >> 1) != u.qh)) continue;
-                        const int row = row0 + ai * HALF + m * 16;
-                        f32x4 lf0, lf1, k0, k1;
-#pragma unroll
-                        for (int e = 0; e < 4; ++e) {
-                            { const float x = acc[ai][bj][m][0][e], l = lb0[e]; const float sg = fast_rcp(1.0f + __expf(-x)), sn = fast_rcp(1.0f + __expf(x)); lf0[e] = __logf(l + (1.0f - l) * sg); k0[e] = (1.0f - l) * sn; }
-                            { const float x = acc[ai][bj][m][1][e], l = lb1[e]; const float sg = fast_rcp(1.0f + __expf(-x)), sn = fast_rcp(1.0f + __expf(x)); lf1[e] = __logf(l + (1.0f - l) * sg); k1[e] = (1.0f - l) * sn; }
+            for (int bj = 0; bj < 2; ++bj)
+#pragma unroll
+                for (int n = 0; n < 2; ++n) {
+                    const int cs = colg0 + bj * HALF - 1024 + 4 * n;
+                    const f32x4 lbv = *(const f32x4*)(lb + cs);
+#pragma unroll
+                    for (int ai = 0; ai < 2; ++ai) {
+                        f32x4 carry = (f32x4){0.f, 0.f, 0.f, 0.f};
+#pragma unroll
+                        for (int m = 0; m < 4; ++m) {
+                            const int row = row0 + ai * HALF + m * 16;
+                            f32x4 v, kk;
+#pragma unroll
+                            for (int e = 0; e < 4; ++e) { const float x = acc[ai][bj][m][n][e], l = lbv[e]; const float sg = fast_rcp(1.0f + __expf(-x)), sn = fast_rcp(1.0f + __expf(x)); v[e] = __logf(l + (1.0f - l) * sg); kk[e] = (1.0f - l) * sn; }
+                            u32x2 w; w.x = cvt_pk_bf16(kk[0], kk[1]); w.y = cvt_pk_bf16(kk[2], kk[3]);
+                            *(u32x2*)(P + (size_t)row * 8192 + colg0 + bj * HALF + 4 * n) = w;
+#pragma unroll
+                            for (int d = 1; d < 16; d <<= 1) {
+#pragma unroll
+                                for (int e = 0; e < 4; ++e) { const float t = __shfl_up(v[e], d, 16); v[e] += (fr >= d) ? t : 0.f; }
+                            }
+                            v += carry;
+#pragma unroll
+                            for (int e = 0; e < 4; ++e) carry[e] = __shfl(v[e], 15, 16);
+                            *(f32x4*)(LF + (size_t)row * 1024 + cs) = v;
                         }
-                        float* lfp = LF + (size_t)row * 1024 + cs; *(f32x4*)lfp = lf0; *(f32x4*)(lfp + 4) = lf1;
-                        u32x4 w; w.x = cvt_pk_bf16(k0[0], k0[1]); w.y = cvt_pk_bf16(k0[2], k0[3]); w.z = cvt_pk_bf16(k1[0], k1[1]); w.w = cvt_pk_bf16(k1[2], k1[3]);
-                        *(u32x4*)(P + (size_t)row * 8192 + colg0 + bj * HALF) = w;
                     }
-            }
+                }
         } else {
             const bool act = (seg == 0 || seg == 3 || seg == 7);
 #pragma unroll
@@ -174,6 +185,15 @@
 #pragma unroll
                     for (int n = 0; n < 2; ++n) { const f32x4 xv = *(const f32x4*)(rowp + bj * HALF + n * 16); *(f32x4*)(rowp + bj * HALF + n * 16) = xv + gv[bj][n] * acc[ai][bj][m][n]; }
                 asm volatile("" ::: "memory"); }
+    }
+};
+
+struct EpiProbe {
+    static constexpr bool PERM = true, AFTER_DRAIN = false;
+    bf16_t* O; int ldc;
+    __device__ __forceinline__ void operator()(const f32x4 (&acc)[2][2][4][2], const Unit& u, int wr, int wc, int fr, int fq) const {
+        Unit t = u; t.pm = u.slab >> 6; t.pn = u.slab & 63; t.qa = -1;
+        EpiRelu2 e{O, ldc}; e(acc, t, wr, wc, fr, fq);
     }
 };
 template <class Epi, class Sched, bool ALIGN_EPI = false, bool SP2 = false, int QM = 0>
@@ -601,36 +621,23 @@
     const int ck = IS_RET ? 5120 + h * 256 + 128 * kb : 1024 + h * 128;
     const int cv = IS_RET ? 6144 + h * 256 + 128 * vb : 2048 + h * 128;
     LAS unsigned char* L = F.lds;
-    LAS float* Bs = (LAS float*)(L + MX_B); LAS float* Qtot = (LAS float*)(L + MX_QTOT); LAS float* Edec = (LAS float*)(L + MX_EDEC);
+    LAS float* Edec = (LAS float*)(L + MX_EDEC);
     const float lg2 = gamma_log2(h);
     f32x4 S[8];
 #pragma unroll
     for (int kt = 0; kt < 8; ++kt) S[kt] = (f32x4){0.f, 0.f, 0.f, 0.f};
     float sumb = 0.f;
+    const int tp = tid >> 4, kc = tid & 15;
+    v4u ka, kbv, va, vbv; f32x4 ba0, ba1, bb0, bb1, bt0, bt1; float btk = 0.f;
+#define P1_LOAD(rowc_) do { const int ra_ = (rowc_) + 2 * tp; \
+        ka = *(const v4u*)(F.P + (size_t)ra_ * 8192 + ck + 8 * kc); kbv = *(const v4u*)(F.P + (size_t)(ra_ + 1) * 8192 + ck + 8 * kc); \
+        va = *(const v4u*)(F.P + (size_t)ra_ * 8192 + cv + 8 * kc); vbv = *(const v4u*)(F.P + (size_t)(ra_ + 1) * 8192 + cv + 8 * kc); \
+        if (!IS_RET) { const float* la_ = F.LF + (size_t)ra_ * 1024 + h * 128 + 8 * kc; const float* lt_ = F.LF + (size_t)((rowc_) + 63) * 1024 + h * 128; \
+            ba0 = *(const f32x4*)la_; ba1 = *(const f32x4*)(la_ + 4); bb0 = *(const f32x4*)(la_ + 1024); bb1 = *(const f32x4*)(la_ + 1028); bt0 = *(const f32x4*)(lt_ + 8 * kc); bt1 = *(const f32x4*)(lt_ + 8 * kc + 4); \
+            if (tid < 128) btk = lt_[tid]; } } while (0)
+    P1_LOAD(row0);
     for (int c = 0; c < nch; ++c) {
-        const int rowc = row0 + 64 * c;
-        if (!IS_RET) {
-            const int k = tid & 127, tq = tid >> 7;
-            float* lfp = F.LF + (size_t)(rowc + 16 * tq) * 1024 + h * 128 + k;
-            float pv[16];
-#pragma unroll
-            for (int i = 0; i < 16; ++i) pv[i] = lfp[(size_t)i * 1024];
-#pragma unroll
-            for (int i = 1; i < 16; ++i) pv[i] += pv[i - 1];
-            Qtot[tq * 128 + k] = pv[15];
-            __syncthreads();
-            float off = 0.f;
-#pragma unroll
-            for (int q = 0; q < 3; ++q) off += (q < tq) ? Qtot[q * 128 + k] : 0.f;
-#pragma unroll
-            for (int i = 0; i < 16; ++i) { const float b = pv[i] + off; lfp[(size_t)i * 1024] = b; Bs[(16 * tq + i) * 128 + k] = b; }
-            __syncthreads();
-            if (tid < 128) sumb += Bs[63 * 128 + tid];
-        }
         {
-            const int tp = tid >> 4, kc = tid & 15, ra = rowc + 2 * tp;
-            const v4u ka = *(const v4u*)(F.P + (size_t)ra * 8192 + ck + 8 * kc), kbv = *(const v4u*)(F.P + (size_t)(ra + 1) * 8192 + ck + 8 * kc);
-            const v4u va = *(const v4u*)(F.P + (size_t)ra * 8192 + cv + 8 * kc), vbv = *(const v4u*)(F.P + (size_t)(ra + 1) * 8192 + cv + 8 * kc);
             float fa[8], fb[8];
             if (IS_RET) {
                 const float za = exp2f(lg2 * (float)(63 - 2 * tp)), zb = exp2f(lg2 * (float)(62 - 2 * tp));
@@ -639,8 +646,10 @@
                 if (tid < 128) Edec[tid] = exp2f(lg2 * 64.0f);
             } else {
 #pragma unroll
-                for (int i = 0; i < 8; ++i) { const float bt = Bs[63 * 128 + 8 * kc + i]; fa[i] = exp2f((bt - Bs[(2 * tp) * 128 + 8 * kc + i]) * LOG2E); fb[i] = exp2f((bt - Bs[(2 * tp + 1) * 128 + 8 * kc + i]) * LOG2E);
+                for (int i = 0; i < 8; ++i) { const float bt = (i < 4) ? bt0[i & 3] : bt1[i & 3], ba = (i < 4) ? ba0[i & 3] : ba1[i & 3], bb = (i < 4) ? bb0[i & 3] : bb1[i & 3];
+                    fa[i] = exp2f((bt - ba) * LOG2E); fb[i] = exp2f((bt - bb) * LOG2E);
                     if (tp == 0) Edec[8 * kc + i] = exp2f(bt * LOG2E); }
+                if (tid < 128) sumb += btk;
             }
 #pragma unroll
             for (int i = 0; i < 8; ++i) {
@@ -653,6 +662,7 @@
             }
         }
         __syncthreads();
+        if (c + 1 < nch) P1_LOAD(row0 + 64 * (c + 1));
         {
             bf16x8 Y[2];
 #pragma unroll
@@ -667,6 +677,7 @@
         }
         __syncthreads();
     }
+#undef P1_LOAD
     if (IS_RET) {
         float* U = (float*)(F.ws + WS_UB) + ((size_t)(sg * HB + h) * 256 + 128 * vb + 16 * wave + l16) * 256 + 128 * kb + 4 * g4;
 #pragma unroll
@@ -677,7 +688,6 @@
         for (int kt = 0; kt < 8; ++kt) *(f32x4*)(U + 16 * kt) = S[kt];
         if (tid < 128) ((float*)(F.ws + WS_DGA))[(size_t)(sg * HA + h) * 128 + tid] = exp2f(sumb * LOG2E);
     }
-    __syncthreads();
 }
 __device__ __forceinline__ void mix1_phase(Frame& F, int l) {
     for (int u = F.wg; u < 960; u += F.G) {
@@ -703,12 +713,14 @@
             if (seq > 0) { const float* s0 = F.state_hgrn + ((size_t)((l * DECB + (seq - 1)) * HA + h) * 128) * 128;
 #pragma unroll
                 for (int e = 0; e < 4; ++e) s[e] = s0[(size_t)(4 * k4 + e) * 128 + v]; }
-            for (int g = 0; g < ng; ++g) {
-                const size_t ub = (size_t)((sg0 + g) * HA + h);
-                *(f32x4*)((float*)(F.ws + WS_SSA) + (ub * 128 + v) * 128 + 4 * k4) = s;
-                const f32x4 u = *(const f32x4*)((const float*)(F.ws + WS_UA) + (ub * 128 + v) * 128 + 4 * k4);
-                const f32x4 d = *(const f32x4*)((const float*)(F.ws + WS_DGA) + ub * 128 + 4 * k4);
-                s = d * s + u;
+            for (int g0 = 0; g0 < ng; g0 += 8) {
+                f32x4 u[8], d[8];
+#pragma unroll
+                for (int i = 0; i < 8; ++i) if (g0 + i < ng) { const size_t ub = (size_t)((sg0 + g0 + i) * HA + h);
+                    u[i] = *(const f32x4*)((const float*)(F.ws + WS_UA) + (ub * 128 + v) * 128 + 4 * k4); d[i] = *(const f32x4*)((const float*)(F.ws + WS_DGA) + ub * 128 + 4 * k4); }
+#pragma unroll
+                for (int i = 0; i < 8; ++i) if (g0 + i < ng) { const size_t ub = (size_t)((sg0 + g0 + i) * HA + h);
+                    *(f32x4*)((float*)(F.ws + WS_SSA) + (ub * 128 + v) * 128 + 4 * k4) = s; s = d[i] * s + u[i]; }
             }
             float* dst = F.out + (seq == 0 ? OFF_SA_P + ((size_t)(l * HA + h) * 128) * 128 : OFF_SA_S + ((size_t)((l * DECB + (seq - 1)) * HA + h) * 128) * 128);
 #pragma unroll
@@ -721,12 +733,14 @@
             if (seq > 0) { const float* s0 = F.state_ret + ((size_t)((l * DECB + (seq - 1)) * HB + h) * 256) * 256;
 #pragma unroll
                 for (int e = 0; e < 4; ++e) s[e] = s0[(size_t)(4 * k4 + e) * 256 + v]; }
-            for (int g = 0; g < ng; ++g) {
-                const size_t ub = (size_t)((sg0 + g) * HB + h);
-                v2u w; w.x = pk2(s[0], s[1]); w.y = pk2(s[2], s[3]);
-                *(v2u*)((bf16*)(F.ws + WS_SSB) + (ub * 256 + v) * 256 + 4 * k4) = w;
-                const f32x4 u = *(const f32x4*)((const float*)(F.ws + WS_UB) + (ub * 256 + v) * 256 + 4 * k4);
-                s = s * gd + u;
+            for (int g0 = 0; g0 < ng; g0 += 8) {
+                f32x4 u[8];
+#pragma unroll
+                for (int i = 0; i < 8; ++i) if (g0 + i < ng) { const size_t ub = (size_t)((sg0 + g0 + i) * HB + h); u[i] = *(const f32x4*)((const float*)(F.ws + WS_UB) + (ub * 256 + v) * 256 + 4 * k4); }
+#pragma unroll
+                for (int i = 0; i < 8; ++i) if (g0 + i < ng) { const size_t ub = (size_t)((sg0 + g0 + i) * HB + h);
+                    v2u w; w.x = pk2(s[0], s[1]); w.y = pk2(s[2], s[3]);
+                    *(v2u*)((bf16*)(F.ws + WS_SSB) + (ub * 256 + v) * 256 + 4 * k4) = w; s = s * gd + u[i]; }
             }
             float* dst = F.out + (seq == 0 ? OFF_SB_P + ((size_t)(l * HB + h) * 256) * 256 : OFF_SB_S + ((size_t)((l * DECB + (seq - 1)) * HB + h) * 256) * 256);
 #pragma unroll
@@ -747,16 +761,17 @@
 #pragma unroll
       for (int kt = 0; kt < 8; ++kt) S[kt] = *(const f32x4*)(ss + 16 * kt); }
     const f32x4 gn4 = *(const f32x4*)(F.hgrn_g + l * 1024 + h * 128 + 16 * wave + 4 * g4);
+    const int tp = tid >> 4, kc = tid & 15;
+    v4u qa, qb, ka, kb, va, vb; f32x4 ba0, ba1, bb0, bb1, br0, br1, bt0, bt1;
+#define P3H_LOAD(rowc_) do { const int ra_ = (rowc_) + 2 * tp; const bf16* pa_ = F.P + (size_t)ra_ * 8192 + h * 128 + 8 * kc; const bf16* pb_ = pa_ + 8192; \
+        qa = *(const v4u*)pa_; qb = *(const v4u*)pb_; ka = *(const v4u*)(pa_ + 1024); kb = *(const v4u*)(pb_ + 1024); va = *(const v4u*)(pa_ + 2048); vb = *(const v4u*)(pb_ + 2048); \
+        const float* la_ = F.LF + (size_t)ra_ * 1024 + h * 128 + 8 * kc; const float* lr_ = F.LF + (size_t)((rowc_) + 31) * 1024 + h * 128 + 8 * kc; const float* lt_ = lr_ + 32 * 1024; \
+        ba0 = *(const f32x4*)la_; ba1 = *(const f32x4*)(la_ + 4); bb0 = *(const f32x4*)(la_ + 1024); bb1 = *(const f32x4*)(la_ + 1028); \
+        br0 = *(const f32x4*)lr_; br1 = *(const f32x4*)(lr_ + 4); bt0 = *(const f32x4*)lt_; bt1 = *(const f32x4*)(lt_ + 4); } while (0)
+    P3H_LOAD(row0);
     for (int c = 0; c < nch; ++c) {
         const int rowc = row0 + 64 * c;
         {
-            const int tp = tid >> 4, kc = tid & 15, ra = rowc + 2 * tp;
-            const bf16* pa = F.P + (size_t)ra * 8192 + h * 128 + 8 * kc; const bf16* pb = pa + 8192;
-            const v4u qa = *(const v4u*)pa, qb = *(const v4u*)pb, ka = *(const v4u*)(pa + 1024), kb = *(const v4u*)(pb + 1024), va = *(const v4u*)(pa + 2048), vb = *(const v4u*)(pb + 2048);
-            const float* la = F.LF + (size_t)ra * 1024 + h * 128 + 8 * kc;
-            const float* lr = F.LF + (size_t)(rowc + 31) * 1024 + h * 128 + 8 * kc; const float* lt = F.LF + (size_t)(rowc + 63) * 1024 + h * 128 + 8 * kc;
-            const f32x4 ba0 = *(const f32x4*)la, ba1 = *(const f32x4*)(la + 4), bb0 = *(const f32x4*)(la + 1024), bb1 = *(const f32x4*)(la + 1028);
-            const f32x4 br0 = *(const f32x4*)lr, br1 = *(const f32x4*)(lr + 4), bt0 = *(const f32x4*)lt, bt1 = *(const f32x4*)(lt + 4);
             unsigned qta[4], qtb[4], kta[4], ktb[4], qha[4], qhb[4];
             float pqa = 0.f, pqb = 0.f, pka = 0.f, pkb = 0.f, pha = 0.f, phb = 0.f;
 #pragma unroll
@@ -784,6 +799,7 @@
             *(LAS v4u*)(L + MX_QH + oa) = (v4u){qha[0], qha[1], qha[2], qha[3]}; *(LAS v4u*)(L + MX_QH + ob) = (v4u){qhb[0], qhb[1], qhb[2], qhb[3]};
         }
         __syncthreads();
+        if (c + 1 < nch) P3H_LOAD(rowc + 64);
         {
             const int jt = wave >> 1;
 #pragma unroll
@@ -852,6 +868,7 @@
         }
         __syncthreads();
     }
+#undef P3H_LOAD
 }
 __device__ __forceinline__ void p3_ret_unit(Frame& F, int l, int sg, int jc, int h) {
     PHASE_IDS();
@@ -861,11 +878,25 @@
     LAS float* Red = (LAS float*)(L + RX_RED);
     const float lg2 = gamma_log2(h);
     const int tp = tid >> 4, kc = tid & 15;
+    const int oa = (2 * tp) * 528 + 16 * kc;
+    v4u k0, k1, k2, k3, v0, v1, v2, v3;
+#define P3R_LOADKV(jp_) do { const bf16* pa_ = F.P + (size_t)(rowg + 64 * (jp_) + 2 * tp) * 8192 + 5120 + h * 256 + 8 * kc; const bf16* pb_ = pa_ + 8192; \
+        k0 = *(const v4u*)pa_; k1 = *(const v4u*)(pa_ + 128); k2 = *(const v4u*)pb_; k3 = *(const v4u*)(pb_ + 128); \
+        v0 = *(const v4u*)(pa_ + 1024); v1 = *(const v4u*)(pa_ + 1024 + 128); v2 = *(const v4u*)(pb_ + 1024); v3 = *(const v4u*)(pb_ + 1024 + 128); } while (0)
+#define P3R_STOREKV() do { *(LAS v4u*)(L + RX_K + oa) = k0; *(LAS v4u*)(L + RX_K + oa + 256) = k1; *(LAS v4u*)(L + RX_K + oa + 528) = k2; *(LAS v4u*)(L + RX_K + oa + 528 + 256) = k3; \
+        _Pragma("unroll") for (int i = 0; i < 8; ++i) { \
+            { const unsigned ua = v0[i >> 1], ub = v2[i >> 1]; const unsigned lo = (i & 1) ? (ua >> 16) : (ua & 0xffffu), hi = (i & 1) ? (ub >> 16) : (ub & 0xffffu); *(LAS unsigned*)(L + RX_VT + tr_off(8 * kc + i, tp)) = lo | (hi << 16); } \
+            { const unsigned ua = v1[i >> 1], ub = v3[i >> 1]; const unsigned lo = (i & 1) ? (ua >> 16) : (ua & 0xffffu), hi = (i & 1) ? (ub >> 16) : (ub & 0xffffu); *(LAS unsigned*)(L + RX_VT + tr_off(128 + 8 * kc + i, tp)) = lo | (hi << 16); } } } while (0)
+    bf16x8 X0[8], X1[8];
     {
         const bf16* pa = F.P + (size_t)(rowq + 2 * tp) * 8192 + 4096 + h * 256 + 8 * kc; const bf16* pb = pa + 8192;
         const v4u a0 = *(const v4u*)pa, a1 = *(const v4u*)(pa + 128), b0 = *(const v4u*)pb, b1 = *(const v4u*)(pb + 128);
-        const int oa = (2 * tp) * 528 + 16 * kc;
+        P3R_LOADKV(0);
+        const bf16* sp = (const bf16*)(F.ws + WS_SSB) + ((size_t)(sg * HB + h) * 256 + 32 * wave + l16) * 256 + 8 * g4;
+#pragma unroll
+        for (int kk = 0; kk < 8; ++kk) { X0[kk] = *(const bf16x8*)(sp + 32 * kk); X1[kk] = *(const bf16x8*)(sp + (size_t)16 * 256 + 32 * kk); }
         *(LAS v4u*)(L + RX_Q + oa) = a0; *(LAS v4u*)(L + RX_Q + oa + 256) = a1; *(LAS v4u*)(L + RX_Q + oa + 528) = b0; *(LAS v4u*)(L + RX_Q + oa + 528 + 256) = b1;
+        P3R_STOREKV();
     }
     f32x4 acc[2][4];
 #pragma unroll
@@ -873,38 +904,17 @@
 #pragma unroll
         for (int j = 0; j < 4; ++j) acc[vt][j] = (f32x4){0.f, 0.f, 0.f, 0.f};
     __syncthreads();
+    if (jc > 0) P3R_LOADKV(1);
     {
-        const bf16* sp = (const bf16*)(F.ws + WS_SSB) + ((size_t)(sg * HB + h) * 256 + 32 * wave + l16) * 256 + 8 * g4;
-#pragma unroll
-        for (int vt = 0; vt < 2; ++vt) {
-            bf16x8 X[8];
-#pragma unroll
-            for (int kk = 0; kk < 8; ++kk) X[kk] = *(const bf16x8*)(sp + (size_t)vt * 16 * 256 + 32 * kk);
-#pragma unroll
-            for (int kk = 0; kk < 8; ++kk)
-#pragma unroll
-                for (int j = 0; j < 4; ++j) acc[vt][j] = __builtin_amdgcn_mfma_f32_16x16x32_bf16(X[kk], ldfrag(L + RX_Q, 528, 16 * j + l16, 64 * kk + 16 * g4), acc[vt][j], 0, 0, 0);
-        }
+#pragma unroll
+        for (int kk = 0; kk < 8; ++kk)
+#pragma unroll
+            for (int j = 0; j < 4; ++j) { const bf16x8 Y = ldfrag(L + RX_Q, 528, 16 * j + l16, 64 * kk + 16 * g4);
+                acc[0][j] = __builtin_amdgcn_mfma_f32_16x16x32_bf16(X0[kk], Y, acc[0][j], 0, 0, 0); acc[1][j] = __builtin_amdgcn_mfma_f32_16x16x32_bf16(X1[kk], Y, acc[1][j], 0, 0, 0); }
 #pragma unroll
         for (int j = 0; j < 4; ++j) { const float xi = exp2f(lg2 * (float)(64 * jc + 16 * j + l16 + 1)); acc[0][j] = acc[0][j] * xi; acc[1][j] = acc[1][j] * xi; }
     }
     for (int jp = 0; jp <= jc; ++jp) {
-        __syncthreads();
-        {
-            const bf16* pa = F.P + (size_t)(rowg + 64 * jp + 2 * tp) * 8192 + 5120 + h * 256 + 8 * kc; const bf16* pb = pa + 8192;
-            const v4u a0 = *(const v4u*)pa, a1 = *(const v4u*)(pa + 128), b0 = *(const v4u*)pb, b1 = *(const v4u*)(pb + 128);
-            const v4u va0 = *(const v4u*)(pa + 1024), va1 = *(const v4u*)(pa + 1024 + 128), vb0 = *(const v4u*)(pb + 1024), vb1 = *(const v4u*)(pb + 1024 + 128);
-            const int oa = (2 * tp) * 528 + 16 * kc;
-            *(LAS v4u*)(L + RX_K + oa) = a0; *(LAS v4u*)(L + RX_K + oa + 256) = a1; *(LAS v4u*)(L + RX_K + oa + 528) = b0; *(LAS v4u*)(L + RX_K + oa + 528 + 256) = b1;
-#pragma unroll
-            for (int i = 0; i < 8; ++i) {
-                { const unsigned ua = va0[i >> 1], ub = vb0[i >> 1]; const unsigned lo = (i & 1) ? (ua >> 16) : (ua & 0xffffu), hi = (i & 1) ? (ub >> 16) : (ub & 0xffffu);
-                  *(LAS unsigned*)(L + RX_VT + tr_off(8 * kc + i, tp)) = lo | (hi << 16); }
-                { const unsigned ua = va1[i >> 1], ub = vb1[i >> 1]; const unsigned lo = (i & 1) ? (ua >> 16) : (ua & 0xffffu), hi = (i & 1) ? (ub >> 16) : (ub & 0xffffu);
-                  *(LAS unsigned*)(L + RX_VT + tr_off(128 + 8 * kc + i, tp)) = lo | (hi << 16); }
-            }
-        }
-        __syncthreads();
         {
             const int jt = wave >> 1; const bool diag = (jp == jc);
 #pragma unroll
@@ -932,7 +942,15 @@
             for (int vt = 0; vt < 2; ++vt) { const bf16x8 X = tr_frag(L + RX_VT, 32 * wave + 16 * vt + l16, 4 * ss + g4);
 #pragma unroll
                 for (int j = 0; j < 4; ++j) acc[vt][j] = __builtin_amdgcn_mfma_f32_16x16x32_bf16(X, ldfrag(L + RX_A, 144, 16 * j + l16, 64 * ss + 16 * g4), acc[vt][j], 0, 0, 0); }
-    }
+        if (jp < jc) {
+            __syncthreads();
+            P3R_STOREKV();
+            __syncthreads();
+            if (jp + 2 <= jc) P3R_LOADKV(jp + 2);
+        }
+    }
+#undef P3R_LOADKV
+#undef P3R_STOREKV
 #pragma unroll
     for (int j = 0; j < 4; ++j) { float q = 0.f;
 #pragma unroll
@@ -1015,10 +1033,15 @@
         if (IN(pb + 1)) {
             pg8::Gemm g{F.H, F.Win_t + (size_t)l * NPROJ * DM, M, NPROJ, DM};
             pg8::EpiInProj E{F.P, F.LF, F.LB + l * 1024, F.RC, F.RS};
-            { pg8::StaticOrder S; S.init(SEQ, NPROJ, DM, F.G, F.wg); pg8::gemm_phase<pg8::EpiInProj, pg8::StaticOrder, true, true, 0>(F.lds + RING_OFF, g, S, E); }
-            { pg8::QuarterOrder S; S.init(NPROJ, DM, F.G, F.wg); pg8::gemm_phase<pg8::EpiInProj, pg8::QuarterOrder, true, true, 1>(F.lds + RING_OFF, g, S, E); }
+            { pg8::StaticOrder S; S.init(M, NPROJ, DM, F.G, F.wg); pg8::gemm_phase<pg8::EpiInProj, pg8::StaticOrder, true, true, 0>(F.lds + RING_OFF, g, S, E); }
+#ifdef PROBE_SAMETILE
+            { xcd_barrier(bar); pg8::SameTileOrder S; S.init(M, NPROJ, DM, F.G, F.wg); pg8::EpiProbe E2{F.U, DFF}; pg8::gemm_phase<pg8::EpiProbe, pg8::SameTileOrder, true, true, 0>(F.lds + RING_OFF, g, S, E2); }
+#endif
         } SEAM(pb + 1);
         if (IN(pb + 2)) { mix1_phase(F, l); } SEAM(pb + 2);
+#ifdef PROBE_MIX1
+        mix1_phase(F, l); xcd_barrier(bar);
+#endif
         if (IN(pb + 3)) { mix2_phase(F, l); } SEAM(pb + 3);
 #ifdef PROBE_MIX2
         mix2_phase(F, l); xcd_barrier(bar);
@@ -1042,8 +1065,7 @@
         if (IN(pb + 7)) {
             pg8::Gemm g{F.H, F.Wup_t + (size_t)l * DFF * DM, M, DFF, DM};
             pg8::EpiRelu2 E{F.U, DFF};
-            { pg8::StaticOrder S; S.init(SEQ, DFF, DM, F.G, F.wg); pg8::gemm_phase<pg8::EpiRelu2, pg8::StaticOrder, true, true, 0>(F.lds + RING_OFF, g, S, E); }
-            { pg8::QuarterOrder S; S.init(DFF, DM, F.G, F.wg); pg8::gemm_phase<pg8::EpiRelu2, pg8::QuarterOrder, true, true, 1>(F.lds + RING_OFF, g, S, E); }
+            { pg8::StaticOrder S; S.init(M, DFF, DM, F.G, F.wg); pg8::gemm_phase<pg8::EpiRelu2, pg8::StaticOrder, true, true, 0>(F.lds + RING_OFF, g, S, E); }
         } SEAM(pb + 7);
         if (IN(pb + 8)) {
             pg8::Gemm g{F.U, F.Wdn_t + (size_t)l * DM * DFF, M, DM, DFF}; pg8::ResidOrder S; S.init(DFF, 16, F.G, F.wg);
```

Result: no change. 5.129 ms (-1.2%).
